# Performance work log

Hardware: AMD Instinct MI355X
Metric: run time of the kernel (lower is better)

Reference implementation:

```python
"""One inference step of a hybrid decoder layer stack (DEPTH layers), run on a prompt group and a sample group that share the same weights.

Per layer: xn = RMSNorm(x). A single combined input projection W_in maps xn to
[B | C | h | q | k | v | gate_conv | gate_attn].
Branch A (short gated conv): u = C*h, y_A = W_conv_out(B * dwconv3(u)), causal depthwise width-3 conv.
Branch B (sliding-window GQA, window 128): 16 query heads and 4 kv heads. Logits get a T5 relative-position
bias (32 log buckets per head, one table shared by all layers) and a learned per-head sink in the softmax
denominator, computed in banded 128-query blocks. y_B = W_attn_out(attn).
Merge: m = sigmoid(gate_conv)*y_A + sigmoid(gate_attn)*y_B, then x = x + W_o(m).
Then x = x + SwiGLU(RMSNorm(x)). Output = final RMSNorm.

Inputs:
  x_prompt   (BATCH, SEQ, D_MODEL)           positions 0..SEQ-1
  x_sample   (DEC_BATCH, DEC_SEQ, D_MODEL)   positions PAST_LEN..PAST_LEN+DEC_SEQ-1
  cache_k    (DEPTH, DEC_BATCH, min(WINDOW,PAST_LEN), N_KV_HEADS, HEAD_DIM)  last window keys
  cache_v    (DEPTH, DEC_BATCH, min(WINDOW,PAST_LEN), N_KV_HEADS, HEAD_DIM)  last window values
  state_conv (DEPTH, DEC_BATCH, CONV_WIDTH-1, D_CONV)  last pre-conv rows u = C*h
  weights (see setup_inputs)
Returns (y_prompt, y_sample, new_k_prompt, new_v_prompt, new_conv_prompt, new_k_sample, new_v_sample, new_conv_sample):
  y_prompt        (BATCH, SEQ, D_MODEL)
  y_sample        (DEC_BATCH, DEC_SEQ, D_MODEL)
  new_k_prompt    (DEPTH, BATCH, min(WINDOW,SEQ), N_KV_HEADS, HEAD_DIM)
  new_v_prompt    (DEPTH, BATCH, min(WINDOW,SEQ), N_KV_HEADS, HEAD_DIM)
  new_conv_prompt (DEPTH, BATCH, CONV_WIDTH-1, D_CONV)
  new_k_sample    (DEPTH, DEC_BATCH, min(WINDOW,PAST_LEN), N_KV_HEADS, HEAD_DIM)  updated window buffer
  new_v_sample    (DEPTH, DEC_BATCH, min(WINDOW,PAST_LEN), N_KV_HEADS, HEAD_DIM)
  new_conv_sample (DEPTH, DEC_BATCH, CONV_WIDTH-1, D_CONV)
"""
import math
import jax, jax.numpy as jnp
from jax import lax

D_MODEL = 2048
BATCH = 4
SEQ = 2048
DEPTH = 1
DEC_BATCH = 128
DEC_SEQ = 8
PAST_LEN = 8192

D_CONV = D_MODEL // 2
CONV_WIDTH = 3
HEAD_DIM = 64
N_HEADS = (D_MODEL // 2) // HEAD_DIM
N_KV_HEADS = N_HEADS // 4
GROUP = N_HEADS // N_KV_HEADS
D_ATTN = N_HEADS * HEAD_DIM
D_KV = N_KV_HEADS * HEAD_DIM
WINDOW = 128
NUM_BUCKETS = 32
MAX_DISTANCE = 128
D_FF = -(-8 * D_MODEL // (3 * 256)) * 256
EPS = 1e-6
SPLIT_SIZES = (D_CONV, D_CONV, D_CONV, D_ATTN, D_KV, D_KV, D_MODEL, D_MODEL)
D_IN_PROJ = 3 * D_CONV + D_ATTN + 2 * D_KV + 2 * D_MODEL


def rms_norm(x, g):
    xf = x.astype(jnp.float32)
    y = xf * lax.rsqrt(jnp.mean(xf * xf, axis=-1, keepdims=True) + EPS)
    return (y * g.astype(jnp.float32)).astype(x.dtype)


def t5_bucket(dist):
    dist = jnp.maximum(dist, 0)
    max_exact = NUM_BUCKETS // 2
    ratio = jnp.log(jnp.maximum(dist, 1).astype(jnp.float32) / max_exact) / math.log(MAX_DISTANCE / max_exact)
    large = max_exact + (ratio * (NUM_BUCKETS - max_exact)).astype(jnp.int32)
    large = jnp.minimum(large, NUM_BUCKETS - 1)
    return jnp.where(dist < max_exact, dist, large)


def window_attend(q, k, v, dist, valid, rel_bias, sinks):
    s = jnp.einsum('...qhgd,...shd->...hgqs', q, k).astype(jnp.float32) * (HEAD_DIM ** -0.5)
    bias = rel_bias.astype(jnp.float32)[t5_bucket(dist)]
    bias = jnp.moveaxis(bias, -1, 0).reshape(N_KV_HEADS, GROUP, dist.shape[0], dist.shape[1])
    s = jnp.where(valid, s + bias, -jnp.inf)
    sink = sinks.astype(jnp.float32).reshape(N_KV_HEADS, GROUP, 1, 1)
    m = jnp.maximum(jnp.max(s, axis=-1, keepdims=True), sink)
    p = jnp.exp(s - m)
    p = p / (jnp.sum(p, axis=-1, keepdims=True) + jnp.exp(sink - m))
    return jnp.einsum('...hgqs,...shd->...qhgd', p.astype(v.dtype), v)


def prompt_attention(q, k, v, rel_bias, sinks):
    b, t = q.shape[0], q.shape[1]
    nb = t // WINDOW
    qb = q.reshape(b, nb, WINDOW, N_KV_HEADS, GROUP, HEAD_DIM)
    kc = k.reshape(b, nb, WINDOW, N_KV_HEADS, HEAD_DIM)
    vc = v.reshape(b, nb, WINDOW, N_KV_HEADS, HEAD_DIM)
    kb = jnp.concatenate([jnp.concatenate([jnp.zeros_like(kc[:, :1]), kc[:, :-1]], axis=1), kc], axis=2)
    vb = jnp.concatenate([jnp.concatenate([jnp.zeros_like(vc[:, :1]), vc[:, :-1]], axis=1), vc], axis=2)
    qi = jnp.arange(WINDOW)[:, None]
    kj = jnp.arange(2 * WINDOW)[None, :]
    dist = qi + WINDOW - kj
    in_win = (dist >= 0) & (dist < WINDOW)
    key_pos = jnp.arange(nb)[:, None, None] * WINDOW - WINDOW + kj[None]
    valid = (in_win[None] & (key_pos >= 0))[:, None, None]
    o = window_attend(qb, kb, vb, dist, valid, rel_bias, sinks)
    return o.reshape(b, t, D_ATTN)


def sample_attention(q, k, v, k_win, v_win, rel_bias, sinks):
    b, t = q.shape[0], q.shape[1]
    wc = k_win.shape[1]
    kf = jnp.concatenate([k_win.astype(k.dtype), k], axis=1)
    vf = jnp.concatenate([v_win.astype(v.dtype), v], axis=1)
    dist = jnp.arange(t)[:, None] + wc - jnp.arange(wc + t)[None, :]
    valid = (dist >= 0) & (dist < WINDOW)
    o = window_attend(q.reshape(b, t, N_KV_HEADS, GROUP, HEAD_DIM), kf, vf, dist, valid, rel_bias, sinks)
    return o.reshape(b, t, D_ATTN), kf[:, -wc:], vf[:, -wc:]


def short_conv(u, prev, w):
    t = u.shape[1]
    full = jnp.concatenate([prev.astype(u.dtype), u], axis=1)
    out = w[0] * full[:, 0:t]
    for j in range(1, CONV_WIDTH):
        out = out + w[j] * full[:, j:j + t]
    return out, full[:, -(CONV_WIDTH - 1):]


def decoder_layer(x, conv_prev, k_win, v_win, rel_bias, w_in, w_conv, w_conv_out, sinks,
                  w_attn_out, w_o, g_mix, g_ffn, w_gate, w_up, w_down):
    b, t = x.shape[0], x.shape[1]
    xn = rms_norm(x, g_mix)
    z = xn @ w_in
    parts = []
    start = 0
    for size in SPLIT_SIZES:
        parts.append(z[..., start:start + size])
        start += size
    b_gate, c_gate, h_conv, q, k, v, gate_c, gate_a = parts
    u = c_gate * h_conv
    if conv_prev is None:
        conv_prev = jnp.zeros((b, CONV_WIDTH - 1, D_CONV), x.dtype)
    conv_out, conv_state = short_conv(u, conv_prev, w_conv)
    y_conv = (b_gate * conv_out) @ w_conv_out
    k = k.reshape(b, t, N_KV_HEADS, HEAD_DIM)
    v = v.reshape(b, t, N_KV_HEADS, HEAD_DIM)
    if k_win is None:
        attn = prompt_attention(q, k, v, rel_bias, sinks)
        wc = min(WINDOW, t)
        k_state, v_state = k[:, t - wc:], v[:, t - wc:]
    else:
        attn, k_state, v_state = sample_attention(q, k, v, k_win, v_win, rel_bias, sinks)
    y_attn = attn @ w_attn_out
    merged = jax.nn.sigmoid(gate_c) * y_conv + jax.nn.sigmoid(gate_a) * y_attn
    h = x + merged @ w_o
    hn = rms_norm(h, g_ffn)
    h = h + (jax.nn.silu(hn @ w_gate) * (hn @ w_up)) @ w_down
    return h, conv_state, k_state, v_state


def setup_inputs(seed: int = 0) -> dict:
    key = jax.random.key(seed)
    ks = jax.random.split(key, 20)
    f32 = jnp.float32
    wc = min(WINDOW, PAST_LEN)

    def nrm(k, shape, scale):
        return jax.random.normal(k, shape, f32) * scale

    return {
        'x_prompt': nrm(ks[0], (BATCH, SEQ, D_MODEL), 1.0),
        'x_sample': nrm(ks[1], (DEC_BATCH, DEC_SEQ, D_MODEL), 1.0),
        'cache_k': nrm(ks[2], (DEPTH, DEC_BATCH, wc, N_KV_HEADS, HEAD_DIM), 1.0),
        'cache_v': nrm(ks[3], (DEPTH, DEC_BATCH, wc, N_KV_HEADS, HEAD_DIM), 1.0),
        'state_conv': nrm(ks[4], (DEPTH, DEC_BATCH, CONV_WIDTH - 1, D_CONV), 1.0),
        'rel_bias': nrm(ks[5], (NUM_BUCKETS, N_HEADS), 0.5),
        'w_in': nrm(ks[6], (DEPTH, D_MODEL, D_IN_PROJ), D_MODEL ** -0.5),
        'w_conv': nrm(ks[7], (DEPTH, CONV_WIDTH, D_CONV), CONV_WIDTH ** -0.5),
        'w_conv_out': nrm(ks[8], (DEPTH, D_CONV, D_MODEL), D_CONV ** -0.5),
        'sinks': nrm(ks[9], (DEPTH, N_HEADS), 0.5),
        'w_attn_out': nrm(ks[10], (DEPTH, D_ATTN, D_MODEL), D_ATTN ** -0.5),
        'w_o': nrm(ks[11], (DEPTH, D_MODEL, D_MODEL), D_MODEL ** -0.5),
        'g_mix': 1.0 + nrm(ks[12], (DEPTH, D_MODEL), 0.02),
        'g_ffn': 1.0 + nrm(ks[13], (DEPTH, D_MODEL), 0.02),
        'w_gate': nrm(ks[14], (DEPTH, D_MODEL, D_FF), D_MODEL ** -0.5),
        'w_up': nrm(ks[15], (DEPTH, D_MODEL, D_FF), D_MODEL ** -0.5),
        'w_down': nrm(ks[16], (DEPTH, D_FF, D_MODEL), D_FF ** -0.5),
        'g_final': 1.0 + nrm(ks[17], (D_MODEL,), 0.02),
    }


def reference(x_prompt, x_sample, cache_k, cache_v, state_conv, rel_bias, w_in, w_conv, w_conv_out,
              sinks, w_attn_out, w_o, g_mix, g_ffn, w_gate, w_up, w_down, g_final):
    hp, hs = x_prompt, x_sample
    kp_l, vp_l, cp_l, ks_l, vs_l, cs_l = [], [], [], [], [], []
    for l in range(DEPTH):
        lw = (w_in[l], w_conv[l], w_conv_out[l], sinks[l], w_attn_out[l], w_o[l],
              g_mix[l], g_ffn[l], w_gate[l], w_up[l], w_down[l])
        hp, cp, kp, vp = decoder_layer(hp, None, None, None, rel_bias, *lw)
        hs, cs, ksm, vsm = decoder_layer(hs, state_conv[l], cache_k[l], cache_v[l], rel_bias, *lw)
        kp_l.append(kp); vp_l.append(vp); cp_l.append(cp)
        ks_l.append(ksm); vs_l.append(vsm); cs_l.append(cs)
    y_prompt = rms_norm(hp, g_final)
    y_sample = rms_norm(hs, g_final)
    return (y_prompt, y_sample, jnp.stack(kp_l), jnp.stack(vp_l), jnp.stack(cp_l),
            jnp.stack(ks_l), jnp.stack(vs_l), jnp.stack(cs_l))
```

## Files before the change

### kernel.hip

```cpp
#include <hip/hip_runtime.h>
#include <cstdio>
#include <cstdint>

#ifndef MK_N_LAUNCHES
#define MK_N_LAUNCHES 1
#endif

#define LAS __attribute__((address_space(3)))
#define GAS __attribute__((address_space(1)))
typedef unsigned short bf16_t;
typedef short bf16x8 __attribute__((ext_vector_type(8)));
typedef float f32x4 __attribute__((ext_vector_type(4)));
typedef unsigned u32x4 __attribute__((ext_vector_type(4)));
typedef unsigned u32x2 __attribute__((ext_vector_type(2)));

constexpr int D = 2048, DC = 1024, DA = 1024, DKV = 256, NIN = 8704, FF = 5632, NGU = 2 * FF;
constexpr int MP = 8192, MS = 1024, M = MP + MS;
constexpr int SEQ = 2048, NBATCH = 4, DBATCH = 128, DSEQ = 8, WIN = 128;
constexpr float EPS = 1e-6f;
constexpr size_t OUT_Y = 0, OUT_KP = (size_t)M * D, OUT_VP = OUT_KP + 131072, OUT_CP = OUT_VP + 131072, OUT_KS = OUT_CP + 8192,
                 OUT_VS = OUT_KS + 4194304, OUT_CS = OUT_VS + 4194304, OUT_END = OUT_CS + 262144;
constexpr size_t MiB = 1u << 20;
constexpr size_t WS_CTL = 0, CTL_ZERO_BYTES = 1 * MiB;
constexpr size_t WS_WIN = 1 * MiB, WS_WC = 35 * MiB, WS_WA = 39 * MiB, WS_WO = 43 * MiB, WS_WGU = 51 * MiB, WS_WD = 95 * MiB;
constexpr size_t WS_XN = 117 * MiB, WS_ACONV = WS_XN, WS_ATT = WS_XN + 18 * MiB;
constexpr size_t WS_BG = 153 * MiB, WS_U = 171 * MiB, WS_Q = 189 * MiB, WS_K = 207 * MiB, WS_V = WS_K + (size_t)M * DKV * 2;
constexpr size_t WS_ACT = WS_XN;
constexpr size_t WS_SG1 = 216 * MiB, WS_SG2 = 252 * MiB;
constexpr size_t WS_END = 288 * MiB;
static_assert(WS_V + (size_t)M * DKV * 2 == 216 * MiB && WS_ACT + (size_t)M * FF * 2 == 216 * MiB, "ws map");
constexpr int CW_BAR = 4096;
constexpr int CW_ROWSS = 32768;

constexpr int RING_BYTES = 131072;
constexpr int LDSCTL_OFF = RING_BYTES, MISC_OFF = LDSCTL_OFF + 320;
constexpr int LDS_BYTES = 147456;
constexpr int NWAVES = 8;

#define LDS_WAIT() asm volatile("s_waitcnt lgkmcnt(0)" ::: "memory")
#define VM_WAIT() asm volatile("s_waitcnt vmcnt(0)" ::: "memory")
typedef float f32x2_t __attribute__((ext_vector_type(2))); typedef __bf16 bf16x2_t __attribute__((ext_vector_type(2)));
__device__ __forceinline__ unsigned cvt_pk_bf16(float lo, float hi) { const f32x2_t v = {lo, hi}; const bf16x2_t b = __builtin_convertvector(v, bf16x2_t); return __builtin_bit_cast(unsigned, b); }
__device__ __forceinline__ float bf_lo(unsigned w) { return __builtin_bit_cast(float, w << 16); }
__device__ __forceinline__ float bf_hi(unsigned w) { return __builtin_bit_cast(float, w & 0xffff0000u); }
__device__ __forceinline__ float fsigmoid(float x) { return __builtin_amdgcn_rcpf(1.0f + __expf(-x)); }
__device__ __forceinline__ float wave_sum(float v) {
#pragma unroll
    for (int o = 1; o < 64; o <<= 1) v += __shfl_xor(v, o);
    return v;
}

namespace pg8 {
constexpr int BM = 256, BK = 64, HALF = 128, HTB = HALF * BK * 2, STAGE_BYTES = 8 * HTB, NXCD = 8, WGM = 8;
__host__ __device__ __forceinline__ int lds_byte(int r, int c) { const int st = (r >> 4) * 2 + (c >> 5), rr = r & 15, cc = c & 31, ob = rr * 64 + cc * 2; return st * 1024 + (ob ^ (((ob >> 9) & 1) << 5)); }
__host__ __device__ __forceinline__ void stage_rc(int b, int& R, int& C) { const int st = b / 1024, sb = b % 1024, swz = sb ^ (((sb >> 9) & 1) << 5); R = (st >> 1) * 16 + swz / 64; C = (st & 1) * 32 + (swz % 64) / 2; }
__host__ __device__ __forceinline__ int perm32(int rho) { const int n = rho >> 4, i = rho & 15; return 8 * (i >> 2) + 4 * n + (i & 3); }

struct Unit { int pm, pn, aux; };
struct OrderMap {
    int nM, nN, nwg, G, c;
    __device__ __forceinline__ void init(int nM_, int nN_, int G_, int c_) { nM = nM_; nN = nN_; nwg = nM * nN; G = G_; c = c_; }
    __device__ __forceinline__ bool tile(int i, int& pm, int& pn) const {
        const long L = (long)i * G + c; if (L >= nwg) return false;
        int wgid = (int)L; { const int q = nwg / NXCD, r = nwg % NXCD, xcd = wgid % NXCD, off = wgid / NXCD; wgid = (xcd < r ? xcd * (q + 1) : r * (q + 1) + (xcd - r) * q) + off; }
        const int nig = WGM * nN, gid = wgid / nig, fm = gid * WGM, gsz = (nM - fm) < WGM ? (nM - fm) : WGM;
        pm = fm + ((wgid % nig) % gsz); pn = (wgid % nig) / gsz; return true;
    }
};
struct SchedG {
    OrderMap o; const char* A; const char* B; size_t tstep;
    __device__ __forceinline__ bool next(int i, Unit& u) const { u.aux = 0; return o.tile(i, u.pm, u.pn); }
    __device__ __forceinline__ const char* a_ptr(const Unit& u) const { return A + (size_t)u.pm * tstep; }
    __device__ __forceinline__ const char* b_ptr(const Unit& u) const { return B + (size_t)u.pn * tstep; }
};
struct SchedMix {
    OrderMap o; const char *A0, *A1, *B0, *B1; size_t tstep;
    __device__ __forceinline__ bool next(int i, Unit& u) const { u.aux = i & 1; return o.tile(i >> 1, u.pm, u.pn); }
    __device__ __forceinline__ const char* a_ptr(const Unit& u) const { return (u.aux ? A1 : A0) + (size_t)u.pm * tstep; }
    __device__ __forceinline__ const char* b_ptr(const Unit& u) const { return (u.aux ? B1 : B0) + (size_t)u.pn * tstep; }
};

template <class Epi, class Sched>
__device__ __forceinline__ void gemm_phase(LAS unsigned char* lds, const int K, const Sched& S, const Epi& E) {
    const int tid = threadIdx.x, wid = __builtin_amdgcn_readfirstlane(tid >> 6), lane = tid & 63, wr = wid >> 2, wc = wid & 3, fr = lane & 15, fq = lane >> 4;
    const int nt = K / BK;
    unsigned voffA[2], voffB[2];
#pragma unroll
    for (int i = 0; i < 2; ++i) { int R, C; stage_rc(tid * 16 + i * 8192, R, C); const int Rb = (R & ~31) + perm32(R & 31);
        voffA[i] = (unsigned)(R * K + C) * 2u; voffB[i] = (unsigned)(Rb * K + C) * 2u; }
    const size_t kstep = (size_t)(BK * 2);
    const size_t hstep = (size_t)HALF * K * 2;
    const unsigned ldsw = (unsigned)wid * 1024u;
    const int aoff = lds_byte(wr * 64 + fr, fq * 8), boff = lds_byte(wc * 32 + fr, fq * 8);
#define PG8_SA(b, h) (((b) * 2 + (h)) * HTB)
#define PG8_SB(b, h) ((4 + (b) * 2 + (h)) * HTB)
#define PG8_STAGE(bufoff, gbase, voff) do { _Pragma("unroll") for (int _i = 0; _i < 2; ++_i) \
        __builtin_amdgcn_global_load_lds((const unsigned*)((const char*)(gbase) + (voff)[_i]), (LAS unsigned*)(lds + (bufoff) + ldsw + _i * 8192), 16, 0, 0); } while (0)
#define PG8_LDA(dst, b, h) do { _Pragma("unroll") for (int m = 0; m < 4; ++m) _Pragma("unroll") for (int k = 0; k < 2; ++k) dst[m][k] = *(const LAS bf16x8*)(lds + PG8_SA(b, h) + aoff + m * 2048 + k * 1024); } while (0)
#define PG8_LDB(dst, b, h) do { _Pragma("unroll") for (int n = 0; n < 2; ++n) _Pragma("unroll") for (int k = 0; k < 2; ++k) dst[n][k] = *(const LAS bf16x8*)(lds + PG8_SB(b, h) + boff + n * 2048 + k * 1024); } while (0)
#define PG8_MMA(ai, bj, At, Bt) do { __builtin_amdgcn_s_setprio(1); _Pragma("unroll") for (int m = 0; m < 4; ++m) _Pragma("unroll") for (int n = 0; n < 2; ++n) _Pragma("unroll") for (int k = 0; k < 2; ++k) \
        acc[ai][bj][m][n] = __builtin_amdgcn_mfma_f32_16x16x32_bf16(Bt[n][k], At[m][k], acc[ai][bj][m][n], 0, 0, 0); __builtin_amdgcn_s_setprio(0); } while (0)
#define PG8_WAIT_V(n) asm volatile("s_waitcnt vmcnt(" #n ")" ::: "memory")
#define PG8_WAIT_L(n) asm volatile("s_waitcnt lgkmcnt(" #n ")" ::: "memory")
#define PG8_BAR __builtin_amdgcn_s_barrier()
#define PG8_SCHED __builtin_amdgcn_sched_barrier(0)
    Unit cur, nxt; int ui = 0;
    if (!S.next(0, cur)) return;
    f32x4 acc[2][2][4][2];
#pragma unroll
    for (int a = 0; a < 2; ++a)
#pragma unroll
        for (int b = 0; b < 2; ++b)
#pragma unroll
            for (int m = 0; m < 4; ++m)
#pragma unroll
                for (int n = 0; n < 2; ++n) acc[a][b][m][n] = (f32x4){0.f, 0.f, 0.f, 0.f};
    bf16x8 At[4][2], B0[2][2], B1[2][2];
    const char* cA = S.a_ptr(cur); const char* cB = S.b_ptr(cur);
    PG8_STAGE(PG8_SB(0, 0), cB, voffB); PG8_STAGE(PG8_SB(0, 1), cB + hstep, voffB); PG8_STAGE(PG8_SA(0, 0), cA, voffA); PG8_STAGE(PG8_SA(0, 1), cA + hstep, voffA);
    if (wr == 1) PG8_BAR;
    PG8_WAIT_V(2); PG8_BAR;
    PG8_STAGE(PG8_SB(1, 0), cB + kstep, voffB); PG8_STAGE(PG8_SA(1, 0), cA + kstep, voffA); PG8_STAGE(PG8_SB(1, 1), cB + hstep + kstep, voffB);
    PG8_WAIT_V(6); PG8_BAR;
    for (;;) {
        const bool has_next = S.next(ui + 1, nxt);
        const char* nA = has_next ? S.a_ptr(nxt) : cA; const char* nB = has_next ? S.b_ptr(nxt) : cB;
        for (int t = 0; t < nt; t += 2) {
            const bool last = (t == nt - 2);
            const char* a1 = cA + (size_t)(t + 1) * kstep;
            const char* a2 = last ? nA : cA + (size_t)(t + 2) * kstep; const char* b2 = last ? nB : cB + (size_t)(t + 2) * kstep;
            const char* a3 = a2 + kstep; const char* b3 = b2 + kstep;
            PG8_LDB(B0, 0, 0); PG8_LDB(B1, 0, 1); PG8_SCHED; PG8_LDA(At, 0, 0); PG8_STAGE(PG8_SA(1, 1), a1 + hstep, voffA);
            PG8_WAIT_V(8); PG8_WAIT_L(0); PG8_BAR; PG8_MMA(0, 0, At, B0); PG8_MMA(0, 1, At, B1); PG8_BAR; PG8_SCHED;
            PG8_LDA(At, 0, 1); PG8_STAGE(PG8_SB(0, 0), b2, voffB); PG8_STAGE(PG8_SB(0, 1), b2 + hstep, voffB); PG8_STAGE(PG8_SA(0, 0), a2, voffA);
            PG8_WAIT_V(8); PG8_WAIT_L(0); PG8_BAR; PG8_MMA(1, 0, At, B0); PG8_MMA(1, 1, At, B1); PG8_BAR; PG8_SCHED;
            PG8_LDB(B0, 1, 0); PG8_LDB(B1, 1, 1); PG8_SCHED; PG8_LDA(At, 1, 0); PG8_STAGE(PG8_SA(0, 1), a2 + hstep, voffA);
            PG8_WAIT_V(8); PG8_WAIT_L(0); PG8_BAR; PG8_MMA(0, 0, At, B0); PG8_MMA(0, 1, At, B1); PG8_BAR; PG8_SCHED;
            PG8_LDA(At, 1, 1); PG8_STAGE(PG8_SB(1, 0), b3, voffB); PG8_STAGE(PG8_SB(1, 1), b3 + hstep, voffB); PG8_STAGE(PG8_SA(1, 0), a3, voffA);
            PG8_WAIT_V(8); PG8_WAIT_L(0); PG8_BAR; PG8_MMA(1, 0, At, B0); PG8_MMA(1, 1, At, B1); PG8_BAR; PG8_SCHED;
        }
        if (wr == 0) PG8_BAR;
        E(acc, cur, wr, wc, fr, fq);
        if (!has_next) break;
        if (!E.keep(cur)) {
#pragma unroll
            for (int a = 0; a < 2; ++a)
#pragma unroll
                for (int b = 0; b < 2; ++b)
#pragma unroll
                    for (int m = 0; m < 4; ++m)
#pragma unroll
                        for (int n = 0; n < 2; ++n) acc[a][b][m][n] = (f32x4){0.f, 0.f, 0.f, 0.f};
        }
        cur = nxt; cA = nA; cB = nB; ++ui;
        if (wr == 1) PG8_BAR;
    }
    PG8_WAIT_V(0);
    PG8_BAR;
#undef PG8_SA
#undef PG8_SB
#undef PG8_STAGE
#undef PG8_LDA
#undef PG8_LDB
#undef PG8_MMA
#undef PG8_WAIT_V
#undef PG8_WAIT_L
#undef PG8_BAR
#undef PG8_SCHED
}

__device__ __forceinline__ u32x4 pack8(const f32x4 v0, const f32x4 v1) { u32x4 w; w.x = cvt_pk_bf16(v0[0], v0[1]); w.y = cvt_pk_bf16(v0[2], v0[3]); w.z = cvt_pk_bf16(v1[0], v1[1]); w.w = cvt_pk_bf16(v1[2], v1[3]); return w; }
__device__ __forceinline__ void unpack8(const u32x4 w, f32x4& v0, f32x4& v1) { v0 = (f32x4){bf_lo(w.x), bf_hi(w.x), bf_lo(w.y), bf_hi(w.y)}; v1 = (f32x4){bf_lo(w.z), bf_hi(w.z), bf_lo(w.w), bf_hi(w.w)}; }

struct EpiIn {
    bf16_t *Bg, *U, *Q, *Kb, *Vb, *SG1, *SG2; float* out;
    __device__ __forceinline__ bool keep(const Unit&) const { return false; }
    __device__ __forceinline__ void operator()(f32x4 (&acc)[2][2][4][2], const Unit& u, int wr, int wc, int fr, int fq) const {
        const int pn = u.pn, row0 = u.pm * BM + wr * 64 + fr, cl = wc * 32 + 8 * fq;
        if (pn >= 4 && pn < 12) {
            const int ch = 128 * (pn - 4) + cl;
#pragma unroll
            for (int ai = 0; ai < 2; ++ai)
#pragma unroll
                for (int m = 0; m < 4; ++m) {
                    const int row = row0 + ai * HALF + m * 16;
                    const f32x4 u0 = acc[ai][0][m][0] * acc[ai][1][m][0], u1 = acc[ai][0][m][1] * acc[ai][1][m][1];
                    *(u32x4*)(U + (size_t)row * DC + ch) = pack8(u0, u1);
                    bool st; size_t idx;
                    if (row < MP) { const int t = row & (SEQ - 1); st = t >= SEQ - 2; idx = OUT_CP + (size_t)((row >> 11) * 2 + (t - (SEQ - 2))) * DC + ch; }
                    else { const int s = row - MP, t = s & 7; st = t >= 6; idx = OUT_CS + (size_t)((s >> 3) * 2 + (t - 6)) * DC + ch; }
                    if (st) { *(f32x4*)(out + idx) = u0; *(f32x4*)(out + idx + 4) = u1; }
                }
            return;
        }
        bf16_t* dst; int ld, col0; float sc = 1.f; bool sig = false; int side = 0;
        if (pn < 4) { dst = Bg; ld = DC; col0 = 256 * pn; }
        else if (pn < 16) { dst = Q; ld = DA; col0 = 256 * (pn - 12); sc = 0.125f; }
        else if (pn == 16) { dst = Kb; ld = DKV; col0 = 0; side = 1; }
        else if (pn == 17) { dst = Vb; ld = DKV; col0 = 0; side = 2; }
        else if (pn < 26) { dst = SG1; ld = D; col0 = 256 * (pn - 18); sig = true; }
        else { dst = SG2; ld = D; col0 = 256 * (pn - 26); sig = true; }
#pragma unroll
        for (int ai = 0; ai < 2; ++ai)
#pragma unroll
            for (int m = 0; m < 4; ++m) {
                const int row = row0 + ai * HALF + m * 16;
                bool st = false; size_t sidx = 0;
                if (side) {
                    if (row < MP) { const int t = row & (SEQ - 1); st = t >= SEQ - WIN; sidx = (side == 1 ? OUT_KP : OUT_VP) + (size_t)((row >> 11) * WIN + (t - (SEQ - WIN))) * DKV; }
                    else { const int s = row - MP; st = true; sidx = (side == 1 ? OUT_KS : OUT_VS) + (size_t)((s >> 3) * WIN + (WIN - DSEQ) + (s & 7)) * DKV; }
                }
#pragma unroll
                for (int bj = 0; bj < 2; ++bj) {
                    f32x4 v0 = acc[ai][bj][m][0], v1 = acc[ai][bj][m][1];
                    if (st) { *(f32x4*)(out + sidx + bj * HALF + cl) = v0; *(f32x4*)(out + sidx + bj * HALF + cl + 4) = v1; }
                    if (sig) {
#pragma unroll
                        for (int j = 0; j < 4; ++j) { v0[j] = fsigmoid(v0[j]); v1[j] = fsigmoid(v1[j]); }
                    } else { v0 = v0 * sc; v1 = v1 * sc; }
                    *(u32x4*)(dst + (size_t)row * ld + col0 + bj * HALF + cl) = pack8(v0, v1);
                }
            }
    }
};
struct EpiMix {
    bf16_t *SG1, *SG2;
    __device__ __forceinline__ bool keep(const Unit& u) const { return u.aux == 0; }
    __device__ __forceinline__ void operator()(f32x4 (&acc)[2][2][4][2], const Unit& u, int wr, int wc, int fr, int fq) const {
        const int row0 = u.pm * BM + wr * 64 + fr, col0 = u.pn * BM + wc * 32 + 8 * fq;
        const bf16_t* g2 = SG2 + (size_t)row0 * D + col0; bf16_t* g1 = SG1 + (size_t)row0 * D + col0;
        if (u.aux == 0) {
#pragma unroll
            for (int s = 0; s < 8; ++s) { const int ai = s >> 2, m = s & 3; const size_t off = (size_t)(ai * HALF + m * 16) * D;
#pragma unroll
                for (int bj = 0; bj < 2; ++bj) {
                    f32x4 a0, a1, c0, c1; unpack8(*(const u32x4*)(g2 + off + bj * HALF), a0, a1); unpack8(*(const u32x4*)(g1 + off + bj * HALF), c0, c1);
#pragma unroll
                    for (int j = 0; j < 4; ++j) { acc[ai][bj][m][0][j] *= c0[j] * __builtin_amdgcn_rcpf(fmaxf(a0[j], 1e-30f)); acc[ai][bj][m][1][j] *= c1[j] * __builtin_amdgcn_rcpf(fmaxf(a1[j], 1e-30f)); }
                } }
        } else {
            u32x4 gv[2][2];
            gv[0][0] = *(const u32x4*)(g2); gv[0][1] = *(const u32x4*)(g2 + HALF);
#pragma unroll
            for (int s = 0; s < 8; ++s) { const int ai = s >> 2, m = s & 3; const size_t off = (size_t)(ai * HALF + m * 16) * D;
                if (s + 1 < 8) { const int ai2 = (s + 1) >> 2, m2 = (s + 1) & 3; const size_t off2 = (size_t)(ai2 * HALF + m2 * 16) * D;
                    gv[(s + 1) & 1][0] = *(const u32x4*)(g2 + off2); gv[(s + 1) & 1][1] = *(const u32x4*)(g2 + off2 + HALF); }
#pragma unroll
                for (int bj = 0; bj < 2; ++bj) { f32x4 a0, a1; unpack8(gv[s & 1][bj], a0, a1);
                    *(u32x4*)(g1 + off + bj * HALF) = pack8(acc[ai][bj][m][0] * a0, acc[ai][bj][m][1] * a1); }
            }
        }
    }
};
struct EpiWo {
    const float *xp, *xs; float* H; bf16_t* HB; float* rowss;
    __device__ __forceinline__ bool keep(const Unit&) const { return false; }
    __device__ __forceinline__ void operator()(f32x4 (&acc)[2][2][4][2], const Unit& u, int wr, int wc, int fr, int fq) const {
        const int row0 = u.pm * BM + wr * 64 + fr, col0 = u.pn * BM + wc * 32 + 8 * fq;
        const float* xb = ((u.pm < MP / BM) ? xp : xs - (size_t)MP * D) + (size_t)row0 * D + col0;
        float* hp = H + (size_t)row0 * D + col0; bf16_t* hb = HB + (size_t)row0 * D + col0; float* rs = rowss + row0;
        f32x4 xv[2][4];
#define WO_LD(s_, buf_) do { const size_t o_ = (size_t)(((s_) >> 2) * HALF + ((s_) & 3) * 16) * D; \
            xv[buf_][0] = *(const f32x4*)(xb + o_); xv[buf_][1] = *(const f32x4*)(xb + o_ + 4); xv[buf_][2] = *(const f32x4*)(xb + o_ + HALF); xv[buf_][3] = *(const f32x4*)(xb + o_ + HALF + 4); } while (0)
        WO_LD(0, 0);
#pragma unroll
        for (int s = 0; s < 8; ++s) { const int ai = s >> 2, m = s & 3; const size_t off = (size_t)(ai * HALF + m * 16) * D;
            if (s + 1 < 8) WO_LD(s + 1, (s + 1) & 1);
            const f32x4 h00 = xv[s & 1][0] + acc[ai][0][m][0], h01 = xv[s & 1][1] + acc[ai][0][m][1], h10 = xv[s & 1][2] + acc[ai][1][m][0], h11 = xv[s & 1][3] + acc[ai][1][m][1];
            *(f32x4*)(hp + off) = h00; *(f32x4*)(hp + off + 4) = h01; *(f32x4*)(hp + off + HALF) = h10; *(f32x4*)(hp + off + HALF + 4) = h11;
            *(u32x4*)(hb + off) = pack8(h00, h01); *(u32x4*)(hb + off + HALF) = pack8(h10, h11);
            float ss = (h00[0] * h00[0] + h00[1] * h00[1]) + (h00[2] * h00[2] + h00[3] * h00[3]) + (h01[0] * h01[0] + h01[1] * h01[1]) + (h01[2] * h01[2] + h01[3] * h01[3])
                     + (h10[0] * h10[0] + h10[1] * h10[1]) + (h10[2] * h10[2] + h10[3] * h10[3]) + (h11[0] * h11[0] + h11[1] * h11[1]) + (h11[2] * h11[2] + h11[3] * h11[3]);
            ss += __shfl_xor(ss, 16); ss += __shfl_xor(ss, 32);
            if (fq == 0) __hip_atomic_fetch_add(rs + ai * HALF + m * 16, ss, __ATOMIC_RELAXED, __HIP_MEMORY_SCOPE_AGENT);
        }
#undef WO_LD
    }
};
struct EpiGU {
    bf16_t* ACT; const float* rowss;
    __device__ __forceinline__ bool keep(const Unit&) const { return false; }
    __device__ __forceinline__ void operator()(f32x4 (&acc)[2][2][4][2], const Unit& u, int wr, int wc, int fr, int fq) const {
        const int row0 = u.pm * BM + wr * 64 + fr, ch = 128 * u.pn + wc * 32 + 8 * fq;
        float rstd[8];
#pragma unroll
        for (int s = 0; s < 8; ++s) rstd[s] = __hip_atomic_load(rowss + row0 + (s >> 2) * HALF + (s & 3) * 16, __ATOMIC_RELAXED, __HIP_MEMORY_SCOPE_AGENT);
#pragma unroll
        for (int s = 0; s < 8; ++s) rstd[s] = __builtin_amdgcn_rsqf(rstd[s] * (1.0f / D) + EPS);
#pragma unroll
        for (int ai = 0; ai < 2; ++ai)
#pragma unroll
            for (int m = 0; m < 4; ++m) {
                const int row = row0 + ai * HALF + m * 16; const float r = rstd[ai * 4 + m];
                f32x4 o[2];
#pragma unroll
                for (int n = 0; n < 2; ++n)
#pragma unroll
                    for (int j = 0; j < 4; ++j) { const float g = acc[ai][0][m][n][j] * r, up = acc[ai][1][m][n][j] * r; o[n][j] = g * fsigmoid(g) * up; }
                *(u32x4*)(ACT + (size_t)row * FF + ch) = pack8(o[0], o[1]);
            }
    }
};
struct EpiDown {
    float* H;
    __device__ __forceinline__ bool keep(const Unit&) const { return false; }
    __device__ __forceinline__ void operator()(f32x4 (&acc)[2][2][4][2], const Unit& u, int wr, int wc, int fr, int fq) const {
        const int row0 = u.pm * BM + wr * 64 + fr, col0 = u.pn * BM + wc * 32 + 8 * fq;
        float* hp = H + (size_t)row0 * D + col0;
        f32x4 xv[2][4];
#define DN_LD(s_, buf_) do { const size_t o_ = (size_t)(((s_) >> 2) * HALF + ((s_) & 3) * 16) * D; \
            xv[buf_][0] = *(const f32x4*)(hp + o_); xv[buf_][1] = *(const f32x4*)(hp + o_ + 4); xv[buf_][2] = *(const f32x4*)(hp + o_ + HALF); xv[buf_][3] = *(const f32x4*)(hp + o_ + HALF + 4); } while (0)
        DN_LD(0, 0);
#pragma unroll
        for (int s = 0; s < 8; ++s) { const int ai = s >> 2, m = s & 3; const size_t off = (size_t)(ai * HALF + m * 16) * D;
            if (s + 1 < 8) DN_LD(s + 1, (s + 1) & 1);
            *(f32x4*)(hp + off) = xv[s & 1][0] + acc[ai][0][m][0]; *(f32x4*)(hp + off + 4) = xv[s & 1][1] + acc[ai][0][m][1];
            *(f32x4*)(hp + off + HALF) = xv[s & 1][2] + acc[ai][1][m][0]; *(f32x4*)(hp + off + HALF + 4) = xv[s & 1][3] + acc[ai][1][m][1];
        }
#undef DN_LD
    }
};
}

#define XB_TMO      128
#define XB_XCNT(j)  (256  + 64 * (j))
#define XB_XSUB(j)  (1280 + 64 * (j))
#define XB_XGEN(j)  (2304 + 64 * (j))
#define XB_TOP      3328
#define XB_TOPGEN   3392
#define XCD_BAR_WORDS 3456
#define XB_SPIN_CAP (1u << 18)
__device__ __forceinline__ unsigned xb_ld(unsigned* p)              { return __hip_atomic_load(p, __ATOMIC_RELAXED, __HIP_MEMORY_SCOPE_AGENT); }
__device__ __forceinline__ unsigned xb_add(unsigned* p, unsigned v) { return __hip_atomic_fetch_add(p, v, __ATOMIC_RELAXED, __HIP_MEMORY_SCOPE_AGENT); }
__device__ __forceinline__ unsigned xb_xcc_id() { return (unsigned)__builtin_amdgcn_s_getreg((3 << 11) | 20) & 0xFu; }
#define XB_SPIN(cond, bar) do { unsigned _sp = 0; while (cond) { __builtin_amdgcn_s_sleep(1); \
    if ((++_sp & 255u) == 0u) { if (xb_ld(&(bar)[XB_TMO])) break; if (_sp > XB_SPIN_CAP) { atomicAdd(&(bar)[XB_TMO], 1u); break; } } } } while (0)
struct XcdBarrier { unsigned* bar; unsigned x; volatile LAS unsigned* st; };
__device__ __forceinline__ XcdBarrier xcd_barrier_post(unsigned* bar, volatile LAS unsigned* st) {
    XcdBarrier b; b.bar = bar; b.x = xb_xcc_id(); b.st = st;
    if (threadIdx.x == 0) (void)xb_add(&bar[XB_XCNT(b.x)], 1u);
    return b;
}
__device__ __forceinline__ void xcd_barrier_complete(unsigned* bar, unsigned x, unsigned& nloc, unsigned& nx) {
    const unsigned G = gridDim.x * gridDim.y * gridDim.z;
    unsigned sum, cnt, mine, sp = 0u;
    for (;;) {
        sum = 0u; cnt = 0u; mine = 0u;
#pragma unroll
        for (unsigned j = 0; j < 16; ++j) { const unsigned c = xb_ld(&bar[XB_XCNT(j)]); sum += c; cnt += (c > 0u) ? 1u : 0u; mine = (j == x) ? c : mine; }
        if (sum == G) break;
        __builtin_amdgcn_s_sleep(1);
        if ((++sp & 255u) == 0u) { if (xb_ld(&bar[XB_TMO])) break; if (sp > XB_SPIN_CAP) { atomicAdd(&bar[XB_TMO], 1u); break; } }
    }
    nloc = mine > 0u ? mine : 1u; nx = cnt > 0u ? cnt : 1u;
}
__device__ __forceinline__ void xcd_barrier(const XcdBarrier& b) {
    asm volatile("s_waitcnt vmcnt(0)" ::: "memory");
    __syncthreads();
    if (threadIdx.x == 0) {
        unsigned* bar = b.bar;
        __builtin_amdgcn_s_waitcnt(0);
        unsigned nloc = b.st[0], nx = b.st[1];
        if (nloc == 0u) { xcd_barrier_complete(bar, b.x, nloc, nx); b.st[0] = nloc; b.st[1] = nx; }
        const unsigned old = xb_add(&bar[XB_XSUB(b.x)], 1u);
        const unsigned gen = old / nloc;
        if (old + 1u == (gen + 1u) * nloc) {
            __builtin_amdgcn_fence(__ATOMIC_RELEASE, "agent");
            asm volatile("s_waitcnt vmcnt(0)" ::: "memory");
            const unsigned og = xb_add(&bar[XB_TOP], 1u);
            const unsigned tg = og / nx;
            if (og + 1u == (tg + 1u) * nx) xb_add(&bar[XB_TOPGEN], 1u);
            else XB_SPIN(xb_ld(&bar[XB_TOPGEN]) == tg, bar);
            __builtin_amdgcn_fence(__ATOMIC_ACQUIRE, "agent");
            xb_add(&bar[XB_XGEN(b.x)], 1u);
            asm volatile("s_waitcnt vmcnt(0)" ::: "memory");
        } else {
            XB_SPIN(xb_ld(&bar[XB_XGEN(b.x)]) == gen, bar);
            __builtin_amdgcn_fence(__ATOMIC_ACQUIRE, "agent");
            asm volatile("s_waitcnt vmcnt(0)" ::: "memory");
        }
    }
    __syncthreads();
}

struct Args {
    const float *x_prompt, *x_sample, *cache_k, *cache_v, *state_conv, *rel_bias, *w_in, *w_conv, *w_conv_out, *sinks, *w_attn_out, *w_o, *g_mix, *g_ffn, *w_gate, *w_up, *w_down, *g_final;
    float* out; unsigned char* ws; int ph_lo, ph_hi;
};
struct Frame { LAS unsigned char* lds; int tid, lane, wave, vcu, G; };

static __device__ const unsigned char T5_BUCKET[128] = {
    0, 1, 2, 3, 4, 5, 6, 7, 8, 9, 10, 11, 12, 13, 14, 15, 16, 16, 16, 17, 17, 18, 18, 18, 19, 19, 19, 20, 20, 20, 20, 21, 21, 21, 21, 22, 22, 22, 22, 22, 23, 23, 23, 23, 23, 23,
    24, 24, 24, 24, 24, 24, 25, 25, 25, 25, 25, 25, 25, 26, 26, 26, 26, 26, 26, 26, 26, 27, 27, 27, 27, 27, 27, 27, 27, 27, 27, 28, 28, 28, 28, 28, 28, 28, 28, 28, 28,
    29, 29, 29, 29, 29, 29, 29, 29, 29, 29, 29, 29, 30, 30, 30, 30, 30, 30, 30, 30, 30, 30, 30, 30, 30, 30, 31, 31, 31, 31, 31, 31, 31, 31, 31, 31, 31, 31, 31, 31, 31};

constexpr int P0_PITCH = 520;
struct P0Item { const float* W; bf16_t* WT; const float* gk; int K, N, k0, n0, dr; };
__device__ __forceinline__ bool p0_decode(const Args& a, unsigned char* ws, int it, P0Item& q) {
    constexpr int T_IN = (D / 128) * (NIN / 128), T_C = (DC / 128) * (D / 128), T_A = T_C, T_O = (D / 128) * (D / 128), T_G = (D / 128) * (FF / 128), T_U = T_G, T_D = (FF / 128) * (D / 128);
    int r = it; q.gk = nullptr;
    if (r < T_IN) { const int nb = NIN / 128; q.W = a.w_in; q.WT = (bf16_t*)(ws + WS_WIN); q.K = D; q.N = NIN; q.k0 = 128 * (r / nb); q.n0 = 128 * (r % nb);
        const int n0 = q.n0; q.dr = n0 < 1024 ? n0 : n0 < 2048 ? 1024 + 2 * (n0 - 1024) : n0 < 3072 ? 1024 + 2 * (n0 - 2048) + 128 : n0; return true; } r -= T_IN;
    if (r < T_C) { const int nb = D / 128; q.W = a.w_conv_out; q.WT = (bf16_t*)(ws + WS_WC); q.K = DC; q.N = D; q.k0 = 128 * (r / nb); q.n0 = 128 * (r % nb); q.dr = q.n0; return true; } r -= T_C;
    if (r < T_A) { const int nb = D / 128; q.W = a.w_attn_out; q.WT = (bf16_t*)(ws + WS_WA); q.K = DA; q.N = D; q.k0 = 128 * (r / nb); q.n0 = 128 * (r % nb); q.dr = q.n0; return true; } r -= T_A;
    if (r < T_O) { const int nb = D / 128; q.W = a.w_o; q.WT = (bf16_t*)(ws + WS_WO); q.K = D; q.N = D; q.k0 = 128 * (r / nb); q.n0 = 128 * (r % nb); q.dr = q.n0; return true; } r -= T_O;
    if (r < T_G) { const int nb = FF / 128; q.W = a.w_gate; q.WT = (bf16_t*)(ws + WS_WGU); q.gk = a.g_ffn; q.K = D; q.N = FF; q.k0 = 128 * (r / nb); q.n0 = 128 * (r % nb); q.dr = 2 * q.n0; return true; } r -= T_G;
    if (r < T_U) { const int nb = FF / 128; q.W = a.w_up; q.WT = (bf16_t*)(ws + WS_WGU); q.gk = a.g_ffn; q.K = D; q.N = FF; q.k0 = 128 * (r / nb); q.n0 = 128 * (r % nb); q.dr = 2 * q.n0 + 128; return true; } r -= T_U;
    if (r < T_D) { const int nb = D / 128; q.W = a.w_down; q.WT = (bf16_t*)(ws + WS_WD); q.K = FF; q.N = D; q.k0 = 128 * (r / nb); q.n0 = 128 * (r % nb); q.dr = q.n0; return true; }
    return false;
}
__device__ __forceinline__ void p0_load(const P0Item& q, int tid, f32x4 (&v)[8]) {
    const int c4 = tid & 31, kr = tid >> 5;
#pragma unroll
    for (int i = 0; i < 4; ++i) { const int k = q.k0 + 2 * (kr + 16 * i); const float* p = q.W + (size_t)k * q.N + q.n0 + 4 * c4;
        v[2 * i] = *(const f32x4*)p; v[2 * i + 1] = *(const f32x4*)(p + q.N);
        if (q.gk) { const float g0 = q.gk[k], g1 = q.gk[k + 1]; v[2 * i] = v[2 * i] * g0; v[2 * i + 1] = v[2 * i + 1] * g1; } }
}
__device__ __forceinline__ void p0_prologue(const Frame& F, const Args& a) {
    unsigned char* ws = a.ws;
    LAS unsigned char* T2 = F.lds;
    const int tid = F.tid;
    constexpr int NITEMS = (D / 128) * (NIN / 128) + 2 * (DC / 128) * (D / 128) + (D / 128) * (D / 128) + 2 * (D / 128) * (FF / 128) + (FF / 128) * (D / 128);
    { float* rs = (float*)((unsigned*)(ws + WS_CTL) + CW_ROWSS); for (int i = F.vcu * (NWAVES * 64) + tid; i < M; i += F.G * (NWAVES * 64)) rs[i] = 0.f; }
    P0Item q, qn; f32x4 v[8];
    int it = F.vcu; bool have = p0_decode(a, ws, it, q);
    if (have) p0_load(q, tid, v);
    while (have) {
        { const int c4 = tid & 31, kr = tid >> 5;
#pragma unroll
          for (int i = 0; i < 4; ++i) { u32x4 w; w.x = cvt_pk_bf16(v[2 * i][0], v[2 * i + 1][0]); w.y = cvt_pk_bf16(v[2 * i][1], v[2 * i + 1][1]); w.z = cvt_pk_bf16(v[2 * i][2], v[2 * i + 1][2]); w.w = cvt_pk_bf16(v[2 * i][3], v[2 * i + 1][3]);
              LAS unsigned char* tp = T2 + (kr + 16 * i) * P0_PITCH + c4 * 16; *(LAS u32x2*)tp = (u32x2){w.x, w.y}; *(LAS u32x2*)(tp + 8) = (u32x2){w.z, w.w}; } }
        __syncthreads();
        it += F.G; const bool hn = p0_decode(a, ws, it, qn);
        if (hn) p0_load(qn, tid, v);
        { const int k8 = tid & 15, nr = tid >> 4;
#pragma unroll
          for (int i = 0; i < 4; ++i) { const int n = nr + 32 * i; LAS const unsigned char* p = T2 + (4 * k8) * P0_PITCH + n * 4;
              u32x4 o; o.x = *(LAS const unsigned*)(p); o.y = *(LAS const unsigned*)(p + P0_PITCH); o.z = *(LAS const unsigned*)(p + 2 * P0_PITCH); o.w = *(LAS const unsigned*)(p + 3 * P0_PITCH);
              *(u32x4*)(q.WT + (size_t)(q.dr + n) * q.K + q.k0 + 8 * k8) = o; } }
        __syncthreads();
        q = qn; have = hn;
    }
    const int gw = F.vcu * NWAVES + F.wave, NGW = F.G * NWAVES;
    bf16_t* XN = (bf16_t*)(ws + WS_XN);
    for (int m = gw; m < M; m += NGW) {
        const float* xrow = (m < MP) ? a.x_prompt + (size_t)m * D : a.x_sample + (size_t)(m - MP) * D;
        const f32x4* xr = (const f32x4*)xrow + F.lane; const f32x4* gr = (const f32x4*)a.g_mix + F.lane;
        f32x4 xv[8]; float s = 0.f;
#pragma unroll
        for (int j = 0; j < 8; ++j) { xv[j] = xr[64 * j]; s += (xv[j][0] * xv[j][0] + xv[j][1] * xv[j][1]) + (xv[j][2] * xv[j][2] + xv[j][3] * xv[j][3]); }
        const float rstd = __builtin_amdgcn_rsqf(wave_sum(s) * (1.0f / D) + EPS);
        u32x2* o8 = (u32x2*)(XN + (size_t)m * D) + F.lane;
#pragma unroll
        for (int j = 0; j < 8; ++j) { const f32x4 g = gr[64 * j]; u32x2 w; w.x = cvt_pk_bf16(xv[j][0] * rstd * g[0], xv[j][1] * rstd * g[1]); w.y = cvt_pk_bf16(xv[j][2] * rstd * g[2], xv[j][3] * rstd * g[3]); o8[64 * j] = w; }
    }
}

constexpr int KIMG_STRIDE = 144, VT_STRIDE = 528;
constexpr int LDS_KIMG = 0, LDS_VT = 256 * KIMG_STRIDE, LDS_LUT = LDS_VT + 64 * VT_STRIDE, LDS_SINK = LDS_LUT + 4 * 128 * 4;
static_assert(LDS_SINK + 16 <= RING_BYTES, "attention LDS");

__device__ __forceinline__ void attn_group(LAS const unsigned char* lds, const int key0, const bf16x8 q0, const bf16x8 q1, const int dist0, const int min_krow, const int hl, bf16_t* outp, const int lane) {
    const int l15 = lane & 15, g = lane >> 4;
    f32x4 s[10];
    LAS const unsigned char* kp = lds + LDS_KIMG + (key0 + l15) * KIMG_STRIDE + g * 16;
#pragma unroll
    for (int T = 0; T < 10; ++T) {
        const bf16x8 k0f = *(LAS const bf16x8*)(kp + T * 16 * KIMG_STRIDE), k1f = *(LAS const bf16x8*)(kp + T * 16 * KIMG_STRIDE + 64);
        f32x4 a = (f32x4){0.f, 0.f, 0.f, 0.f};
        a = __builtin_amdgcn_mfma_f32_16x16x32_bf16(k0f, q0, a, 0, 0, 0);
        a = __builtin_amdgcn_mfma_f32_16x16x32_bf16(k1f, q1, a, 0, 0, 0);
        s[T] = a;
    }
    LAS const float* lut = (LAS const float*)(lds + LDS_LUT) + hl * 128;
    float mx = -INFINITY;
#pragma unroll
    for (int T = 0; T < 10; ++T)
#pragma unroll
        for (int r = 0; r < 4; ++r) {
            const int kk = 16 * T + 4 * g + r, dist = dist0 - kk;
            const bool valid = ((unsigned)dist < 128u) && (key0 + kk >= min_krow);
            const float v = valid ? s[T][r] + lut[dist & 127] : -INFINITY;
            s[T][r] = v; mx = fmaxf(mx, v);
        }
    mx = fmaxf(mx, __shfl_xor(mx, 16)); mx = fmaxf(mx, __shfl_xor(mx, 32));
    const float sink = ((LAS const float*)(lds + LDS_SINK))[hl];
    mx = fmaxf(mx, sink);
    float sum = 0.f;
#pragma unroll
    for (int T = 0; T < 10; ++T)
#pragma unroll
        for (int r = 0; r < 4; ++r) { const float p = __expf(s[T][r] - mx); s[T][r] = p; sum += p; }
    sum += __shfl_xor(sum, 16); sum += __shfl_xor(sum, 32);
    sum += __expf(sink - mx);
    const float inv = 1.0f / sum;
    bf16x8 pf[5];
#pragma unroll
    for (int P = 0; P < 5; ++P) pf[P] = __builtin_bit_cast(bf16x8, pg8::pack8(s[2 * P] * inv, s[2 * P + 1] * inv));
#pragma unroll
    for (int dt = 0; dt < 4; ++dt) {
        f32x4 o = (f32x4){0.f, 0.f, 0.f, 0.f};
        LAS const unsigned char* vp = lds + LDS_VT + (16 * dt + l15) * VT_STRIDE + (key0 + 4 * g) * 2;
#pragma unroll
        for (int P = 0; P < 5; ++P) {
            const u32x2 lo = *(LAS const u32x2*)(vp + 64 * P), hi = *(LAS const u32x2*)(vp + 64 * P + 32);
            const bf16x8 vf = __builtin_bit_cast(bf16x8, (u32x4){lo.x, lo.y, hi.x, hi.y});
            o = __builtin_amdgcn_mfma_f32_16x16x32_bf16(vf, pf[P], o, 0, 0, 0);
        }
        u32x2 w; w.x = cvt_pk_bf16(o[0], o[1]); w.y = cvt_pk_bf16(o[2], o[3]);
        *(u32x2*)(outp + 16 * dt + 4 * g) = w;
    }
}

__device__ __forceinline__ void p2_attention_conv(const Frame& F, const Args& a) {
    unsigned char* ws = a.ws;
    const bf16_t* Qb = (const bf16_t*)(ws + WS_Q); const bf16_t* Kb = (const bf16_t*)(ws + WS_K); const bf16_t* Vb = (const bf16_t*)(ws + WS_V);
    bf16_t* ATT = (bf16_t*)(ws + WS_ATT);
    LAS unsigned char* lds = F.lds;
    const int tid = F.tid, lane = F.lane, wave = F.wave, l15 = lane & 15, g = lane >> 4;
    for (int u = blockIdx.x; u < NBATCH * 16 * 4; u += F.G) {
        const int b = u >> 6, nb = (u >> 2) & 15, kvh = u & 3;
        __syncthreads();
        {
            const int hl = tid >> 7, dist = tid & 127;
            ((LAS float*)(lds + LDS_LUT))[tid] = a.rel_bias[T5_BUCKET[dist] * 16 + kvh * 4 + hl];
            if (tid < 4) ((LAS float*)(lds + LDS_SINK))[tid] = a.sinks[kvh * 4 + tid];
        }
#pragma unroll
        for (int i = 0; i < 4; ++i) {
            const int id = tid + 512 * i, r = id >> 3, c8 = id & 7, t = nb * WIN - WIN + r;
            u32x4 kv = (u32x4){0u, 0u, 0u, 0u}, vv = (u32x4){0u, 0u, 0u, 0u};
            if (t >= 0) { const size_t off = (size_t)(b * SEQ + t) * DKV + kvh * 64 + c8 * 8; kv = *(const u32x4*)(Kb + off); vv = *(const u32x4*)(Vb + off); }
            *(LAS u32x4*)(lds + LDS_KIMG + r * KIMG_STRIDE + c8 * 16) = kv;
            LAS unsigned char* vt = lds + LDS_VT + (c8 * 8) * VT_STRIDE + r * 2;
            *(LAS bf16_t*)(vt + 0 * VT_STRIDE) = (bf16_t)(vv.x & 0xffffu); *(LAS bf16_t*)(vt + 1 * VT_STRIDE) = (bf16_t)(vv.x >> 16);
            *(LAS bf16_t*)(vt + 2 * VT_STRIDE) = (bf16_t)(vv.y & 0xffffu); *(LAS bf16_t*)(vt + 3 * VT_STRIDE) = (bf16_t)(vv.y >> 16);
            *(LAS bf16_t*)(vt + 4 * VT_STRIDE) = (bf16_t)(vv.z & 0xffffu); *(LAS bf16_t*)(vt + 5 * VT_STRIDE) = (bf16_t)(vv.z >> 16);
            *(LAS bf16_t*)(vt + 6 * VT_STRIDE) = (bf16_t)(vv.w & 0xffffu); *(LAS bf16_t*)(vt + 7 * VT_STRIDE) = (bf16_t)(vv.w >> 16);
        }
        __syncthreads();
        const int hl = wave >> 1, head = kvh * 4 + hl;
#pragma unroll 1
        for (int i = 0; i < 4; ++i) {
            const int qg = (wave & 1) * 4 + i, qi0 = 16 * qg, key0 = 16 * (qg & ~1);
            const size_t row = (size_t)b * SEQ + nb * WIN + qi0 + l15;
            const bf16_t* qp = Qb + row * DA + head * 64 + 8 * g;
            const bf16x8 q0 = *(const bf16x8*)qp, q1 = *(const bf16x8*)(qp + 32);
            attn_group(lds, key0, q0, q1, qi0 + l15 + WIN - key0, nb == 0 ? WIN : 0, hl, ATT + row * DA + head * 64, lane);
        }
    }
    for (int u = blockIdx.x; u < DBATCH * 4; u += F.G) {
        const int b = u >> 2, kvh = u & 3;
        __syncthreads();
        {
            const int hl = tid >> 7, dist = tid & 127;
            ((LAS float*)(lds + LDS_LUT))[tid] = a.rel_bias[T5_BUCKET[dist] * 16 + kvh * 4 + hl];
            if (tid < 4) ((LAS float*)(lds + LDS_SINK))[tid] = a.sinks[kvh * 4 + tid];
        }
#pragma unroll
        for (int i = 0; i < 4; ++i) {
            const int id = tid + 512 * i, j = id >> 4, c4 = id & 15;
            const size_t off = ((size_t)(b * WIN + j) * 4 + kvh) * 64 + c4 * 4;
            const f32x4 kf = *(const f32x4*)(a.cache_k + off), vf = *(const f32x4*)(a.cache_v + off);
            if (j >= DSEQ) { const size_t oo = ((size_t)(b * WIN + j - DSEQ) * 4 + kvh) * 64 + c4 * 4; *(f32x4*)(a.out + OUT_KS + oo) = kf; *(f32x4*)(a.out + OUT_VS + oo) = vf; }
            u32x2 kw; kw.x = cvt_pk_bf16(kf[0], kf[1]); kw.y = cvt_pk_bf16(kf[2], kf[3]);
            *(LAS u32x2*)(lds + LDS_KIMG + j * KIMG_STRIDE + c4 * 8) = kw;
            const unsigned v01 = cvt_pk_bf16(vf[0], vf[1]), v23 = cvt_pk_bf16(vf[2], vf[3]);
            LAS unsigned char* vt = lds + LDS_VT + (c4 * 4) * VT_STRIDE + j * 2;
            *(LAS bf16_t*)(vt + 0 * VT_STRIDE) = (bf16_t)(v01 & 0xffffu); *(LAS bf16_t*)(vt + 1 * VT_STRIDE) = (bf16_t)(v01 >> 16);
            *(LAS bf16_t*)(vt + 2 * VT_STRIDE) = (bf16_t)(v23 & 0xffffu); *(LAS bf16_t*)(vt + 3 * VT_STRIDE) = (bf16_t)(v23 >> 16);
        }
        if (tid < 256) {
            const int r = WIN + (tid >> 3), c8 = tid & 7;
            u32x4 kv = (u32x4){0u, 0u, 0u, 0u}, vv = (u32x4){0u, 0u, 0u, 0u};
            if (r < WIN + DSEQ) { const size_t off = (size_t)(MP + b * DSEQ + (r - WIN)) * DKV + kvh * 64 + c8 * 8; kv = *(const u32x4*)(Kb + off); vv = *(const u32x4*)(Vb + off); }
            *(LAS u32x4*)(lds + LDS_KIMG + r * KIMG_STRIDE + c8 * 16) = kv;
            LAS unsigned char* vt = lds + LDS_VT + (c8 * 8) * VT_STRIDE + r * 2;
            *(LAS bf16_t*)(vt + 0 * VT_STRIDE) = (bf16_t)(vv.x & 0xffffu); *(LAS bf16_t*)(vt + 1 * VT_STRIDE) = (bf16_t)(vv.x >> 16);
            *(LAS bf16_t*)(vt + 2 * VT_STRIDE) = (bf16_t)(vv.y & 0xffffu); *(LAS bf16_t*)(vt + 3 * VT_STRIDE) = (bf16_t)(vv.y >> 16);
            *(LAS bf16_t*)(vt + 4 * VT_STRIDE) = (bf16_t)(vv.z & 0xffffu); *(LAS bf16_t*)(vt + 5 * VT_STRIDE) = (bf16_t)(vv.z >> 16);
            *(LAS bf16_t*)(vt + 6 * VT_STRIDE) = (bf16_t)(vv.w & 0xffffu); *(LAS bf16_t*)(vt + 7 * VT_STRIDE) = (bf16_t)(vv.w >> 16);
        }
        __syncthreads();
        if (wave < 2) {
            const int t = l15 & 7, hl = 2 * wave + (l15 >> 3), head = kvh * 4 + hl;
            const size_t row = (size_t)MP + b * DSEQ + t;
            const bf16_t* qp = Qb + row * DA + head * 64 + 8 * g;
            const bf16x8 q0 = *(const bf16x8*)qp, q1 = *(const bf16x8*)(qp + 32);
            attn_group(lds, 0, q0, q1, t + WIN, 0, hl, ATT + row * DA + head * 64, lane);
        }
    }
    __syncthreads();
    {
        const bf16_t* U = (const bf16_t*)(ws + WS_U); const bf16_t* Bg = (const bf16_t*)(ws + WS_BG); bf16_t* AC = (bf16_t*)(ws + WS_ACONV);
        for (int id = blockIdx.x * (NWAVES * 64) + tid; id < M * (DC / 8); id += F.G * (NWAVES * 64)) {
            const int row = id >> 7, c = (id & 127) * 8;
            f32x4 u2a, u2b, u1a, u1b, u0a, u0b, ba, bb;
            pg8::unpack8(*(const u32x4*)(U + (size_t)row * DC + c), u0a, u0b);
            pg8::unpack8(*(const u32x4*)(Bg + (size_t)row * DC + c), ba, bb);
            int t; const float* st = nullptr;
            if (row < MP) t = row & (SEQ - 1); else { const int s = row - MP; t = s & 7; st = a.state_conv + (size_t)(s >> 3) * 2 * DC + c; }
            if (t >= 1) pg8::unpack8(*(const u32x4*)(U + (size_t)(row - 1) * DC + c), u1a, u1b);
            else if (st) { u1a = *(const f32x4*)(st + DC); u1b = *(const f32x4*)(st + DC + 4); }
            else { u1a = (f32x4){0.f, 0.f, 0.f, 0.f}; u1b = u1a; }
            if (t >= 2) pg8::unpack8(*(const u32x4*)(U + (size_t)(row - 2) * DC + c), u2a, u2b);
            else if (st) { const float* p = st + (t == 1 ? DC : 0); u2a = *(const f32x4*)p; u2b = *(const f32x4*)(p + 4); }
            else { u2a = (f32x4){0.f, 0.f, 0.f, 0.f}; u2b = u2a; }
            const f32x4 w0a = *(const f32x4*)(a.w_conv + c), w0b = *(const f32x4*)(a.w_conv + c + 4), w1a = *(const f32x4*)(a.w_conv + DC + c), w1b = *(const f32x4*)(a.w_conv + DC + c + 4),
                        w2a = *(const f32x4*)(a.w_conv + 2 * DC + c), w2b = *(const f32x4*)(a.w_conv + 2 * DC + c + 4);
            const f32x4 oa = ba * (w0a * u2a + w1a * u1a + w2a * u0a), ob = bb * (w0b * u2b + w1b * u1b + w2b * u0b);
            *(u32x4*)(AC + (size_t)row * DC + c) = pg8::pack8(oa, ob);
        }
    }
}

__device__ __forceinline__ void p7_final_norm(const Frame& F, const Args& a) {
    const int gw = F.vcu * NWAVES + F.wave, NGW = F.G * NWAVES;
    for (int m = gw; m < M; m += NGW) {
        f32x4* xr = (f32x4*)(a.out + OUT_Y + (size_t)m * D) + F.lane; const f32x4* gr = (const f32x4*)a.g_final + F.lane;
        f32x4 v[8]; float s = 0.f;
#pragma unroll
        for (int j = 0; j < 8; ++j) { v[j] = xr[64 * j]; s += (v[j][0] * v[j][0] + v[j][1] * v[j][1]) + (v[j][2] * v[j][2] + v[j][3] * v[j][3]); }
        const float rstd = __builtin_amdgcn_rsqf(wave_sum(s) * (1.0f / D) + EPS);
#pragma unroll
        for (int j = 0; j < 8; ++j) xr[64 * j] = v[j] * rstd * gr[64 * j];
    }
}

constexpr int N_PHASES = 8;
__global__ void __launch_bounds__(NWAVES * 64, 2) fwd_kernel(Args args) {
    extern __shared__ __attribute__((aligned(16))) unsigned char lds_raw[];
    Frame F;
    F.lds = (LAS unsigned char*)lds_raw;
    F.tid = threadIdx.x; F.lane = F.tid & 63; F.wave = __builtin_amdgcn_readfirstlane(F.tid >> 6);
    F.G = gridDim.x; { const int bx = blockIdx.x; F.vcu = (F.G % 8 == 0) ? (bx % 8) * (F.G / 8) + bx / 8 : bx; }
    unsigned char* ws = args.ws;
    unsigned* ctl = (unsigned*)(ws + WS_CTL);
    volatile LAS unsigned* MISC = (volatile LAS unsigned*)(F.lds + MISC_OFF);
    for (int u = F.tid; u < (LDS_BYTES - LDSCTL_OFF) / 4; u += NWAVES * 64) ((LAS unsigned*)(F.lds + LDSCTL_OFF))[u] = 0u;
    __syncthreads();
    XcdBarrier bar; bar.bar = ctl + CW_BAR; bar.x = 0; bar.st = nullptr;
    if (MK_N_LAUNCHES == 1) bar = xcd_barrier_post(ctl + CW_BAR, MISC + 8);
    const int lo = args.ph_lo, hi = args.ph_hi;
#define IN(k) (lo <= (k) && (k) < hi)
#define SEAM(k) do { if (IN(k) && IN((k) + 1)) xcd_barrier(bar); } while (0)
    float* rowss = (float*)(ctl + CW_ROWSS);

#ifndef REP0
#define REP0 1
#endif
#ifndef REP2
#define REP2 1
#endif
#ifndef REP5
#define REP5 1
#endif
    if (IN(0)) { for (int rep = 0; rep < REP0; ++rep) { p0_prologue(F, args); SEAM(0); } }
    if (IN(1)) {
        pg8::SchedG S; S.o.init(M / 256, NIN / 256, F.G, (int)blockIdx.x); S.A = (const char*)(ws + WS_XN); S.B = (const char*)(ws + WS_WIN); S.tstep = (size_t)256 * D * 2;
        pg8::EpiIn E{(bf16_t*)(ws + WS_BG), (bf16_t*)(ws + WS_U), (bf16_t*)(ws + WS_Q), (bf16_t*)(ws + WS_K), (bf16_t*)(ws + WS_V), (bf16_t*)(ws + WS_SG1), (bf16_t*)(ws + WS_SG2), args.out};
        pg8::gemm_phase(F.lds, D, S, E);
        SEAM(1);
    }
    if (IN(2)) { for (int rep = 0; rep < REP2; ++rep) { p2_attention_conv(F, args); SEAM(2); } }
    if (IN(3)) {
        pg8::SchedMix S; S.o.init(M / 256, D / 256, F.G, (int)blockIdx.x);
        S.A0 = (const char*)(ws + WS_ACONV); S.A1 = (const char*)(ws + WS_ATT); S.B0 = (const char*)(ws + WS_WC); S.B1 = (const char*)(ws + WS_WA); S.tstep = (size_t)256 * DC * 2;
        pg8::EpiMix E{(bf16_t*)(ws + WS_SG1), (bf16_t*)(ws + WS_SG2)};
        pg8::gemm_phase(F.lds, DC, S, E);
        SEAM(3);
    }
    if (IN(4)) {
        pg8::SchedG S; S.o.init(M / 256, D / 256, F.G, (int)blockIdx.x); S.A = (const char*)(ws + WS_SG1); S.B = (const char*)(ws + WS_WO); S.tstep = (size_t)256 * D * 2;
        pg8::EpiWo E{args.x_prompt, args.x_sample, args.out + OUT_Y, (bf16_t*)(ws + WS_SG2), rowss};
        pg8::gemm_phase(F.lds, D, S, E);
        SEAM(4);
    }
    if (IN(5)) {
        pg8::SchedG S; S.o.init(M / 256, NGU / 256, F.G, (int)blockIdx.x); S.A = (const char*)(ws + WS_SG2); S.B = (const char*)(ws + WS_WGU); S.tstep = (size_t)256 * D * 2;
        pg8::EpiGU E{(bf16_t*)(ws + WS_ACT), rowss};
        for (int rep = 0; rep < REP5; ++rep) { pg8::gemm_phase(F.lds, D, S, E); SEAM(5); }
    }
    if (IN(6)) {
        pg8::SchedG S; S.o.init(M / 256, D / 256, F.G, (int)blockIdx.x); S.A = (const char*)(ws + WS_ACT); S.B = (const char*)(ws + WS_WD); S.tstep = (size_t)256 * FF * 2;
        pg8::EpiDown E{args.out + OUT_Y};
        pg8::gemm_phase(F.lds, FF, S, E);
        SEAM(6);
    }
    if (IN(7)) { p7_final_norm(F, args); }
#undef IN
#undef SEAM
}

extern "C" void kernel_launch(void* const* d_in, const int* in_sizes, int n_in, void* d_out, int out_size, void* d_ws, size_t ws_size, hipStream_t stream) {
    static int grid = 0;
    if (grid == 0) {
        if (n_in != 18 || (size_t)out_size != OUT_END || ws_size < WS_END) { fprintf(stderr, "kernel_launch: unexpected shapes: n_in %d out %d ws %zu (need %zu)\n", n_in, out_size, ws_size, (size_t)WS_END); grid = -1; return; }
        int dev = 0, cus = 0, per_cu = 0;
        if (hipGetDevice(&dev) != hipSuccess || hipDeviceGetAttribute(&cus, hipDeviceAttributeMultiprocessorCount, dev) != hipSuccess) { grid = -1; return; }
        if (hipFuncSetAttribute((const void*)fwd_kernel, hipFuncAttributeMaxDynamicSharedMemorySize, LDS_BYTES) != hipSuccess) { fprintf(stderr, "kernel_launch: hipFuncSetAttribute failed\n"); grid = -1; return; }
        if (hipOccupancyMaxActiveBlocksPerMultiprocessor(&per_cu, (const void*)fwd_kernel, NWAVES * 64, LDS_BYTES) != hipSuccess || per_cu < 1) { fprintf(stderr, "kernel_launch: occupancy query says %d blocks per CU\n", per_cu); per_cu = 1; }
        (void)hipGetLastError();
        grid = cus;
    }
    if (grid < 0) return;
    (void)hipMemsetAsync((char*)d_ws + WS_CTL, 0, CTL_ZERO_BYTES, stream);
    Args a{};
    a.x_prompt = (const float*)d_in[0]; a.x_sample = (const float*)d_in[1]; a.cache_k = (const float*)d_in[2]; a.cache_v = (const float*)d_in[3]; a.state_conv = (const float*)d_in[4];
    a.rel_bias = (const float*)d_in[5]; a.w_in = (const float*)d_in[6]; a.w_conv = (const float*)d_in[7]; a.w_conv_out = (const float*)d_in[8]; a.sinks = (const float*)d_in[9];
    a.w_attn_out = (const float*)d_in[10]; a.w_o = (const float*)d_in[11]; a.g_mix = (const float*)d_in[12]; a.g_ffn = (const float*)d_in[13]; a.w_gate = (const float*)d_in[14];
    a.w_up = (const float*)d_in[15]; a.w_down = (const float*)d_in[16]; a.g_final = (const float*)d_in[17];
    a.out = (float*)d_out; a.ws = (unsigned char*)d_ws;
    if (MK_N_LAUNCHES == 1) {
        a.ph_lo = 0; a.ph_hi = N_PHASES;
        void* kargs[] = {&a};
        hipError_t e = hipLaunchCooperativeKernel((const void*)fwd_kernel, dim3(grid), dim3(NWAVES * 64), kargs, LDS_BYTES, stream);
        if (e != hipSuccess) fprintf(stderr, "kernel_launch: cooperative launch failed: %s (grid %d)\n", hipGetErrorString(e), grid);
    } else {
        for (int p = 0; p < N_PHASES; ++p) {
            a.ph_lo = p; a.ph_hi = p + 1;
            hipLaunchKernelGGL(fwd_kernel, dim3(grid), dim3(NWAVES * 64), LDS_BYTES, stream, a);
        }
    }
}
```

Before: 1.277 ms.

## Stream mix, Wo, gate-up and down GEMMs in one dataflow phase

Folds the four post-attention GEMM phases (mix, W_o, SwiGLU gate-up, down projection) into one streamed persistent schedule. Each 256-row block publishes a counter when its tiles finish, and dependent tiles poll those counters instead of waiting at grid-wide barriers. The down projection is split into two K-halves that write partial sums separately, and the second half is added in the final norm. This is meant to remove three global barriers and the load-imbalance tails between phases. The cost is spin-polling with a timeout fallback, write-through buffer stores, extra workspace, and a more complex, riskier schedule.

```diff
diff --git a/kernel.hip b/kernel.hip
--- a/kernel.hip
+++ b/kernel.hip
@@ -25,12 +25,15 @@
 constexpr size_t WS_WIN = 1 * MiB, WS_WC = 35 * MiB, WS_WA = 39 * MiB, WS_WO = 43 * MiB, WS_WGU = 51 * MiB, WS_WD = 95 * MiB;
 constexpr size_t WS_XN = 117 * MiB, WS_ACONV = WS_XN, WS_ATT = WS_XN + 18 * MiB;
 constexpr size_t WS_BG = 153 * MiB, WS_U = 171 * MiB, WS_Q = 189 * MiB, WS_K = 207 * MiB, WS_V = WS_K + (size_t)M * DKV * 2;
-constexpr size_t WS_ACT = WS_XN;
 constexpr size_t WS_SG1 = 216 * MiB, WS_SG2 = 252 * MiB;
-constexpr size_t WS_END = 288 * MiB;
-static_assert(WS_V + (size_t)M * DKV * 2 == 216 * MiB && WS_ACT + (size_t)M * FF * 2 == 216 * MiB, "ws map");
+constexpr size_t WS_ACT1 = WS_BG;
+constexpr size_t WS_ACT2 = 288 * MiB;
+constexpr size_t WS_END = 288 * MiB + (size_t)14 * 256 * FF * 2;
+static_assert(WS_V + (size_t)M * DKV * 2 == 216 * MiB && WS_ACT1 + (size_t)22 * 256 * FF * 2 <= 216 * MiB, "ws map");
 constexpr int CW_BAR = 4096;
 constexpr int CW_ROWSS = 32768;
+constexpr int CW_CNT = 16384;
+constexpr int CW_TMO = 8;
 
 constexpr int RING_BYTES = 131072;
 constexpr int LDSCTL_OFF = RING_BYTES, MISC_OFF = LDSCTL_OFF + 320;
@@ -223,13 +226,72 @@
             }
     }
 };
-struct EpiMix {
+enum { K_MIX0 = 0, K_MIX1 = 1, K_WO = 2, K_GU = 3, K_DN0 = 4, K_DN1 = 5 };
+struct SU { int kind, pm, pn; };
+struct SParams { const char* a; const char* b; int nt; unsigned pitch2; unsigned* dep; unsigned need; unsigned* pub; };
+struct StreamCtx {
+    const char *ACONV, *ATT, *WC, *WA, *MERGED, *WO, *HB, *WGU, *ACT1, *ACT2, *WD; unsigned* cnt;
+};
+constexpr int ACT_SPLIT_PM = 22;
+constexpr int CNT_MIX = 0, CNT_WO = 1, CNT_GU = 2;
+struct StreamSched {
+    int x, r; StreamCtx c;
+    __device__ __forceinline__ static void tile8(int x, int t, int& pm, int& pn) {
+        if (t < 32) { pm = x + 8 * (t & 3); pn = t >> 2; } else { const int s = 4 * x + (t - 32); pm = 32 + (s >> 3); pn = s & 7; } }
+    __device__ __forceinline__ bool next(int k, SU& u) const {
+        const int nmix = (r < 4) ? 2 : 1;
+        int e, aux = 0;
+        if (k < 2 * nmix) { e = r + 32 * (k >> 1); aux = k & 1; } else e = r + 32 * (k - nmix);
+        if (e >= 342) return false;
+        if (e < 36) { u.kind = aux ? K_MIX1 : K_MIX0; tile8(x, e, u.pm, u.pn); }
+        else if (e < 72) { u.kind = K_WO; tile8(x, e - 36, u.pm, u.pn); }
+        else if (e < 270) { const int q = e - 72; u.kind = K_GU;
+            if (q < 160) { const int w = q & 31; u.pm = x + 8 * (w & 3); u.pn = 8 * (q >> 5) + (w >> 2); }
+            else if (q < 176) { const int w = q - 160; u.pm = x + 8 * (w & 3); u.pn = 40 + (w >> 2); }
+            else { const int sidx = 22 * x + (q - 176); u.pm = 32 + sidx / 44; u.pn = sidx % 44; } }
+        else { const int q = e - 270; u.kind = (q & 1) ? K_DN1 : K_DN0; tile8(x, q >> 1, u.pm, u.pn); }
+        return true;
+    }
+    __device__ __forceinline__ void params(const SU& u, SParams& p) const {
+        p.dep = nullptr; p.need = 0; p.pub = nullptr;
+        switch (u.kind) {
+        case K_MIX0: p.a = c.ACONV + (size_t)u.pm * (256 * DC * 2); p.b = c.WC + (size_t)u.pn * (256 * DC * 2); p.nt = DC / 64; p.pitch2 = DC * 2; break;
+        case K_MIX1: p.a = c.ATT + (size_t)u.pm * (256 * DA * 2); p.b = c.WA + (size_t)u.pn * (256 * DA * 2); p.nt = DA / 64; p.pitch2 = DA * 2; p.pub = c.cnt + (CNT_MIX * 36 + u.pm) * 64; break;
+        case K_WO: p.a = c.MERGED + (size_t)u.pm * (256 * D * 2); p.b = c.WO + (size_t)u.pn * (256 * D * 2); p.nt = D / 64; p.pitch2 = D * 2;
+            p.dep = c.cnt + (CNT_MIX * 36 + u.pm) * 64; p.need = 64; p.pub = c.cnt + (CNT_WO * 36 + u.pm) * 64; break;
+        case K_GU: p.a = c.HB + (size_t)u.pm * (256 * D * 2); p.b = c.WGU + (size_t)u.pn * (256 * D * 2); p.nt = D / 64; p.pitch2 = D * 2;
+            p.dep = c.cnt + (CNT_WO * 36 + u.pm) * 64; p.need = 64; p.pub = c.cnt + (CNT_GU * 36 + u.pm) * 64; break;
+        default: { const int h = (u.kind == K_DN1);
+            p.a = (u.pm < ACT_SPLIT_PM ? c.ACT1 + (size_t)u.pm * (256 * FF * 2) : c.ACT2 + (size_t)(u.pm - ACT_SPLIT_PM) * (256 * FF * 2)) + h * (FF);
+            p.b = c.WD + (size_t)u.pn * (256 * FF * 2) + h * (FF); p.nt = FF / 128; p.pitch2 = FF * 2;
+            p.dep = c.cnt + (CNT_GU * 36 + u.pm) * 64; p.need = 352; } break;
+        }
+    }
+};
+__device__ __forceinline__ bool stream_poll_once(unsigned* dep, unsigned need) {
+    const bool ok = (unsigned)__builtin_amdgcn_readfirstlane(__hip_atomic_load(dep, __ATOMIC_RELAXED, __HIP_MEMORY_SCOPE_AGENT)) >= need;
+    if (ok) { __builtin_amdgcn_fence(__ATOMIC_ACQUIRE, "agent"); asm volatile("s_waitcnt vmcnt(0)" ::: "memory"); }
+    return ok;
+}
+__device__ __forceinline__ void stream_poll_block(unsigned* dep, unsigned need, unsigned* tmo) {
+    unsigned spins = 0;
+    while ((unsigned)__builtin_amdgcn_readfirstlane(__hip_atomic_load(dep, __ATOMIC_RELAXED, __HIP_MEMORY_SCOPE_AGENT)) < need) {
+        __builtin_amdgcn_s_sleep(2);
+        if ((++spins & 1023u) == 0u) { if (__hip_atomic_load(tmo, __ATOMIC_RELAXED, __HIP_MEMORY_SCOPE_AGENT) != 0u) break; if (spins > (1u << 21)) { __hip_atomic_store(tmo, 1u, __ATOMIC_RELAXED, __HIP_MEMORY_SCOPE_AGENT); break; } }
+    }
+    __builtin_amdgcn_fence(__ATOMIC_ACQUIRE, "agent"); asm volatile("s_waitcnt vmcnt(0)" ::: "memory");
+}
+__device__ __forceinline__ __amdgpu_buffer_rsrc_t mk_rsrc(const void* p) { return __builtin_amdgcn_make_buffer_rsrc(const_cast<void*>(p), 0, 0x7fffffff, 0x00020000); }
+__device__ __forceinline__ void st16_wt(__amdgpu_buffer_rsrc_t rs, unsigned off, u32x4 v) { __builtin_amdgcn_raw_buffer_store_b128(v, rs, off, 0, 16); }
+
+struct EpiStream {
     bf16_t *SG1, *SG2;
-    __device__ __forceinline__ bool keep(const Unit& u) const { return u.aux == 0; }
-    __device__ __forceinline__ void operator()(f32x4 (&acc)[2][2][4][2], const Unit& u, int wr, int wc, int fr, int fq) const {
-        const int row0 = u.pm * BM + wr * 64 + fr, col0 = u.pn * BM + wc * 32 + 8 * fq;
-        const bf16_t* g2 = SG2 + (size_t)row0 * D + col0; bf16_t* g1 = SG1 + (size_t)row0 * D + col0;
-        if (u.aux == 0) {
+    const float *xp, *xs; float* H; float* rowss; bf16_t *ACT1, *ACT2;
+    __device__ __forceinline__ bool keep(const SU& u) const { return u.kind == K_MIX0; }
+    __device__ __forceinline__ void operator()(f32x4 (&acc)[2][2][4][2], const SU& u, int wr, int wc, int fr, int fq) const {
+        const int row0 = u.pm * BM + wr * 64 + fr, cl = wc * 32 + 8 * fq;
+        if (u.kind == K_MIX0) {
+            const size_t o0 = (size_t)row0 * D + u.pn * BM + cl; const bf16_t* g2 = SG2 + o0; const bf16_t* g1 = SG1 + o0;
 #pragma unroll
             for (int s = 0; s < 8; ++s) { const int ai = s >> 2, m = s & 3; const size_t off = (size_t)(ai * HALF + m * 16) * D;
 #pragma unroll
@@ -238,88 +300,194 @@
 #pragma unroll
                     for (int j = 0; j < 4; ++j) { acc[ai][bj][m][0][j] *= c0[j] * __builtin_amdgcn_rcpf(fmaxf(a0[j], 1e-30f)); acc[ai][bj][m][1][j] *= c1[j] * __builtin_amdgcn_rcpf(fmaxf(a1[j], 1e-30f)); }
                 } }
-        } else {
+        } else if (u.kind == K_MIX1) {
+            const size_t o0 = (size_t)row0 * D + u.pn * BM + cl; const bf16_t* g2 = SG2 + o0;
+            const __amdgpu_buffer_rsrc_t rs = mk_rsrc(SG1); const unsigned ob = (unsigned)o0 * 2u;
             u32x4 gv[2][2];
             gv[0][0] = *(const u32x4*)(g2); gv[0][1] = *(const u32x4*)(g2 + HALF);
 #pragma unroll
-            for (int s = 0; s < 8; ++s) { const int ai = s >> 2, m = s & 3; const size_t off = (size_t)(ai * HALF + m * 16) * D;
-                if (s + 1 < 8) { const int ai2 = (s + 1) >> 2, m2 = (s + 1) & 3; const size_t off2 = (size_t)(ai2 * HALF + m2 * 16) * D;
+            for (int s = 0; s < 8; ++s) { const int ai = s >> 2, m = s & 3; const unsigned off = (unsigned)(ai * HALF + m * 16) * D;
+                if (s + 1 < 8) { const size_t off2 = (size_t)(((s + 1) >> 2) * HALF + ((s + 1) & 3) * 16) * D;
                     gv[(s + 1) & 1][0] = *(const u32x4*)(g2 + off2); gv[(s + 1) & 1][1] = *(const u32x4*)(g2 + off2 + HALF); }
 #pragma unroll
                 for (int bj = 0; bj < 2; ++bj) { f32x4 a0, a1; unpack8(gv[s & 1][bj], a0, a1);
-                    *(u32x4*)(g1 + off + bj * HALF) = pack8(acc[ai][bj][m][0] * a0, acc[ai][bj][m][1] * a1); }
+                    st16_wt(rs, ob + (off + bj * HALF) * 2u, pack8(acc[ai][bj][m][0] * a0, acc[ai][bj][m][1] * a1)); }
             }
-        }
-    }
-};
-struct EpiWo {
-    const float *xp, *xs; float* H; bf16_t* HB; float* rowss;
-    __device__ __forceinline__ bool keep(const Unit&) const { return false; }
-    __device__ __forceinline__ void operator()(f32x4 (&acc)[2][2][4][2], const Unit& u, int wr, int wc, int fr, int fq) const {
-        const int row0 = u.pm * BM + wr * 64 + fr, col0 = u.pn * BM + wc * 32 + 8 * fq;
-        const float* xb = ((u.pm < MP / BM) ? xp : xs - (size_t)MP * D) + (size_t)row0 * D + col0;
-        float* hp = H + (size_t)row0 * D + col0; bf16_t* hb = HB + (size_t)row0 * D + col0; float* rs = rowss + row0;
-        f32x4 xv[2][4];
+        } else if (u.kind == K_WO) {
+            const size_t o0 = (size_t)row0 * D + u.pn * BM + cl;
+            const float* xb = ((u.pm < MP / BM) ? xp : xs - (size_t)MP * D) + o0;
+            const __amdgpu_buffer_rsrc_t rh = mk_rsrc(H), rb = mk_rsrc(SG2); const unsigned oh = (unsigned)o0 * 4u, obf = (unsigned)o0 * 2u;
+            float* rsum = rowss + row0;
+            f32x4 xv[2][4];
 #define WO_LD(s_, buf_) do { const size_t o_ = (size_t)(((s_) >> 2) * HALF + ((s_) & 3) * 16) * D; \
             xv[buf_][0] = *(const f32x4*)(xb + o_); xv[buf_][1] = *(const f32x4*)(xb + o_ + 4); xv[buf_][2] = *(const f32x4*)(xb + o_ + HALF); xv[buf_][3] = *(const f32x4*)(xb + o_ + HALF + 4); } while (0)
-        WO_LD(0, 0);
-#pragma unroll
-        for (int s = 0; s < 8; ++s) { const int ai = s >> 2, m = s & 3; const size_t off = (size_t)(ai * HALF + m * 16) * D;
-            if (s + 1 < 8) WO_LD(s + 1, (s + 1) & 1);
-            const f32x4 h00 = xv[s & 1][0] + acc[ai][0][m][0], h01 = xv[s & 1][1] + acc[ai][0][m][1], h10 = xv[s & 1][2] + acc[ai][1][m][0], h11 = xv[s & 1][3] + acc[ai][1][m][1];
-            *(f32x4*)(hp + off) = h00; *(f32x4*)(hp + off + 4) = h01; *(f32x4*)(hp + off + HALF) = h10; *(f32x4*)(hp + off + HALF + 4) = h11;
-            *(u32x4*)(hb + off) = pack8(h00, h01); *(u32x4*)(hb + off + HALF) = pack8(h10, h11);
-            float ss = (h00[0] * h00[0] + h00[1] * h00[1]) + (h00[2] * h00[2] + h00[3] * h00[3]) + (h01[0] * h01[0] + h01[1] * h01[1]) + (h01[2] * h01[2] + h01[3] * h01[3])
-                     + (h10[0] * h10[0] + h10[1] * h10[1]) + (h10[2] * h10[2] + h10[3] * h10[3]) + (h11[0] * h11[0] + h11[1] * h11[1]) + (h11[2] * h11[2] + h11[3] * h11[3]);
-            ss += __shfl_xor(ss, 16); ss += __shfl_xor(ss, 32);
-            if (fq == 0) __hip_atomic_fetch_add(rs + ai * HALF + m * 16, ss, __ATOMIC_RELAXED, __HIP_MEMORY_SCOPE_AGENT);
-        }
+            WO_LD(0, 0);
+#pragma unroll
+            for (int s = 0; s < 8; ++s) { const int ai = s >> 2, m = s & 3; const unsigned off = (unsigned)(ai * HALF + m * 16) * D;
+                if (s + 1 < 8) WO_LD(s + 1, (s + 1) & 1);
+                const f32x4 h00 = xv[s & 1][0] + acc[ai][0][m][0], h01 = xv[s & 1][1] + acc[ai][0][m][1], h10 = xv[s & 1][2] + acc[ai][1][m][0], h11 = xv[s & 1][3] + acc[ai][1][m][1];
+                st16_wt(rh, oh + off * 4u, __builtin_bit_cast(u32x4, h00)); st16_wt(rh, oh + off * 4u + 16u, __builtin_bit_cast(u32x4, h01));
+                st16_wt(rh, oh + (off + HALF) * 4u, __builtin_bit_cast(u32x4, h10)); st16_wt(rh, oh + (off + HALF) * 4u + 16u, __builtin_bit_cast(u32x4, h11));
+                st16_wt(rb, obf + off * 2u, pack8(h00, h01)); st16_wt(rb, obf + (off + HALF) * 2u, pack8(h10, h11));
+                float ss = (h00[0] * h00[0] + h00[1] * h00[1]) + (h00[2] * h00[2] + h00[3] * h00[3]) + (h01[0] * h01[0] + h01[1] * h01[1]) + (h01[2] * h01[2] + h01[3] * h01[3])
+                         + (h10[0] * h10[0] + h10[1] * h10[1]) + (h10[2] * h10[2] + h10[3] * h10[3]) + (h11[0] * h11[0] + h11[1] * h11[1]) + (h11[2] * h11[2] + h11[3] * h11[3]);
+                ss += __shfl_xor(ss, 16); ss += __shfl_xor(ss, 32);
+                if (fq == 0) __hip_atomic_fetch_add(rsum + ai * HALF + m * 16, ss, __ATOMIC_RELAXED, __HIP_MEMORY_SCOPE_AGENT);
+            }
 #undef WO_LD
-    }
-};
-struct EpiGU {
-    bf16_t* ACT; const float* rowss;
-    __device__ __forceinline__ bool keep(const Unit&) const { return false; }
-    __device__ __forceinline__ void operator()(f32x4 (&acc)[2][2][4][2], const Unit& u, int wr, int wc, int fr, int fq) const {
-        const int row0 = u.pm * BM + wr * 64 + fr, ch = 128 * u.pn + wc * 32 + 8 * fq;
-        float rstd[8];
-#pragma unroll
-        for (int s = 0; s < 8; ++s) rstd[s] = __hip_atomic_load(rowss + row0 + (s >> 2) * HALF + (s & 3) * 16, __ATOMIC_RELAXED, __HIP_MEMORY_SCOPE_AGENT);
-#pragma unroll
-        for (int s = 0; s < 8; ++s) rstd[s] = __builtin_amdgcn_rsqf(rstd[s] * (1.0f / D) + EPS);
-#pragma unroll
-        for (int ai = 0; ai < 2; ++ai)
-#pragma unroll
-            for (int m = 0; m < 4; ++m) {
-                const int row = row0 + ai * HALF + m * 16; const float r = rstd[ai * 4 + m];
+        } else if (u.kind == K_GU) {
+            const int ch = 128 * u.pn + cl;
+            float rstd[8];
+#pragma unroll
+            for (int s = 0; s < 8; ++s) rstd[s] = __hip_atomic_load(rowss + row0 + (s >> 2) * HALF + (s & 3) * 16, __ATOMIC_RELAXED, __HIP_MEMORY_SCOPE_AGENT);
+#pragma unroll
+            for (int s = 0; s < 8; ++s) rstd[s] = __builtin_amdgcn_rsqf(rstd[s] * (1.0f / D) + EPS);
+            const bool lo = u.pm < ACT_SPLIT_PM;
+            const __amdgpu_buffer_rsrc_t ra = mk_rsrc(lo ? ACT1 : ACT2);
+            const unsigned oa = (unsigned)(((size_t)(row0 - (lo ? 0 : ACT_SPLIT_PM * BM)) * FF + ch) * 2);
+#pragma unroll
+            for (int s = 0; s < 8; ++s) { const int ai = s >> 2, m = s & 3; const float rr = rstd[s];
                 f32x4 o[2];
 #pragma unroll
                 for (int n = 0; n < 2; ++n)
 #pragma unroll
-                    for (int j = 0; j < 4; ++j) { const float g = acc[ai][0][m][n][j] * r, up = acc[ai][1][m][n][j] * r; o[n][j] = g * fsigmoid(g) * up; }
-                *(u32x4*)(ACT + (size_t)row * FF + ch) = pack8(o[0], o[1]);
+                    for (int j = 0; j < 4; ++j) { const float g = acc[ai][0][m][n][j] * rr, up = acc[ai][1][m][n][j] * rr; o[n][j] = g * fsigmoid(g) * up; }
+                st16_wt(ra, oa + (unsigned)(ai * HALF + m * 16) * (FF * 2), pack8(o[0], o[1]));
             }
-    }
-};
-struct EpiDown {
-    float* H;
-    __device__ __forceinline__ bool keep(const Unit&) const { return false; }
-    __device__ __forceinline__ void operator()(f32x4 (&acc)[2][2][4][2], const Unit& u, int wr, int wc, int fr, int fq) const {
-        const int row0 = u.pm * BM + wr * 64 + fr, col0 = u.pn * BM + wc * 32 + 8 * fq;
-        float* hp = H + (size_t)row0 * D + col0;
-        f32x4 xv[2][4];
+        } else if (u.kind == K_DN0) {
+            float* hp = H + (size_t)row0 * D + u.pn * BM + cl;
+            f32x4 xv[2][4];
 #define DN_LD(s_, buf_) do { const size_t o_ = (size_t)(((s_) >> 2) * HALF + ((s_) & 3) * 16) * D; \
             xv[buf_][0] = *(const f32x4*)(hp + o_); xv[buf_][1] = *(const f32x4*)(hp + o_ + 4); xv[buf_][2] = *(const f32x4*)(hp + o_ + HALF); xv[buf_][3] = *(const f32x4*)(hp + o_ + HALF + 4); } while (0)
-        DN_LD(0, 0);
-#pragma unroll
-        for (int s = 0; s < 8; ++s) { const int ai = s >> 2, m = s & 3; const size_t off = (size_t)(ai * HALF + m * 16) * D;
-            if (s + 1 < 8) DN_LD(s + 1, (s + 1) & 1);
-            *(f32x4*)(hp + off) = xv[s & 1][0] + acc[ai][0][m][0]; *(f32x4*)(hp + off + 4) = xv[s & 1][1] + acc[ai][0][m][1];
-            *(f32x4*)(hp + off + HALF) = xv[s & 1][2] + acc[ai][1][m][0]; *(f32x4*)(hp + off + HALF + 4) = xv[s & 1][3] + acc[ai][1][m][1];
-        }
+            DN_LD(0, 0);
+#pragma unroll
+            for (int s = 0; s < 8; ++s) { const int ai = s >> 2, m = s & 3; const size_t off = (size_t)(ai * HALF + m * 16) * D;
+                if (s + 1 < 8) DN_LD(s + 1, (s + 1) & 1);
+                *(f32x4*)(hp + off) = xv[s & 1][0] + acc[ai][0][m][0]; *(f32x4*)(hp + off + 4) = xv[s & 1][1] + acc[ai][0][m][1];
+                *(f32x4*)(hp + off + HALF) = xv[s & 1][2] + acc[ai][1][m][0]; *(f32x4*)(hp + off + HALF + 4) = xv[s & 1][3] + acc[ai][1][m][1];
+            }
 #undef DN_LD
+        } else {
+            bf16_t* pb = SG1 + (size_t)row0 * D + u.pn * BM + cl;
+#pragma unroll
+            for (int s = 0; s < 8; ++s) { const int ai = s >> 2, m = s & 3; const size_t off = (size_t)(ai * HALF + m * 16) * D;
+#pragma unroll
+                for (int bj = 0; bj < 2; ++bj) *(u32x4*)(pb + off + bj * HALF) = pack8(acc[ai][bj][m][0], acc[ai][bj][m][1]); }
+        }
     }
 };
+
+template <class Epi, class Sched>
+__device__ __forceinline__ void gemm_stream(LAS unsigned char* lds, volatile LAS unsigned* flagw, const Sched& S, const Epi& E, unsigned* tmo) {
+    const int tid = threadIdx.x, wid = __builtin_amdgcn_readfirstlane(tid >> 6), lane = tid & 63, wr = wid >> 2, wc = wid & 3, fr = lane & 15, fq = lane >> 4;
+    int R0, C0; stage_rc(tid * 16, R0, C0); const int Rb0 = (R0 & ~31) + perm32(R0 & 31);
+    const size_t kstep = (size_t)(BK * 2);
+    const unsigned ldsw = (unsigned)wid * 1024u;
+    const int aoff = lds_byte(wr * 64 + fr, fq * 8), boff = lds_byte(wc * 32 + fr, fq * 8);
+#define PG8_SA(b, h) (((b) * 2 + (h)) * HTB)
+#define PG8_SB(b, h) ((4 + (b) * 2 + (h)) * HTB)
+#define PG8_STAGE(bufoff, gbase, voff, rstep) do { \
+        __builtin_amdgcn_global_load_lds((const unsigned*)((const char*)(gbase) + (voff)), (LAS unsigned*)(lds + (bufoff) + ldsw), 16, 0, 0); \
+        __builtin_amdgcn_global_load_lds((const unsigned*)((const char*)(gbase) + (rstep) + (voff)), (LAS unsigned*)(lds + (bufoff) + ldsw + 8192), 16, 0, 0); } while (0)
+#define PG8_LDA(dst, b, h) do { _Pragma("unroll") for (int m = 0; m < 4; ++m) _Pragma("unroll") for (int k = 0; k < 2; ++k) dst[m][k] = *(const LAS bf16x8*)(lds + PG8_SA(b, h) + aoff + m * 2048 + k * 1024); } while (0)
+#define PG8_LDB(dst, b, h) do { _Pragma("unroll") for (int n = 0; n < 2; ++n) _Pragma("unroll") for (int k = 0; k < 2; ++k) dst[n][k] = *(const LAS bf16x8*)(lds + PG8_SB(b, h) + boff + n * 2048 + k * 1024); } while (0)
+#define PG8_MMA(ai, bj, At, Bt) do { __builtin_amdgcn_s_setprio(1); _Pragma("unroll") for (int m = 0; m < 4; ++m) _Pragma("unroll") for (int n = 0; n < 2; ++n) _Pragma("unroll") for (int k = 0; k < 2; ++k) \
+        acc[ai][bj][m][n] = __builtin_amdgcn_mfma_f32_16x16x32_bf16(Bt[n][k], At[m][k], acc[ai][bj][m][n], 0, 0, 0); __builtin_amdgcn_s_setprio(0); } while (0)
+#define PG8_WAIT_V(n) asm volatile("s_waitcnt vmcnt(" #n ")" ::: "memory")
+#define PG8_WAIT_L(n) asm volatile("s_waitcnt lgkmcnt(" #n ")" ::: "memory")
+#define PG8_BAR __builtin_amdgcn_s_barrier()
+#define PG8_SCHED __builtin_amdgcn_sched_barrier(0)
+#define PG8_ZERO_ACC() do { _Pragma("unroll") for (int a = 0; a < 2; ++a) _Pragma("unroll") for (int b = 0; b < 2; ++b) _Pragma("unroll") for (int m = 0; m < 4; ++m) _Pragma("unroll") for (int n = 0; n < 2; ++n) acc[a][b][m][n] = (f32x4){0.f, 0.f, 0.f, 0.f}; } while (0)
+    SU cur, nxt; SParams pc, pq; int ui = 0;
+    if (!S.next(0, cur)) return;
+    S.params(cur, pc);
+    f32x4 acc[2][2][4][2];
+    PG8_ZERO_ACC();
+    bf16x8 At[4][2], B0[2][2], B1[2][2];
+    unsigned known0 = 0u, known1 = 0u, known2 = 0u, known3 = 0u;
+#define PG8_KNOWN(idx) ((((idx) < 32 ? known0 : (idx) < 64 ? known1 : (idx) < 96 ? known2 : known3) >> ((idx) & 31)) & 1u)
+#define PG8_SETKNOWN(idx) do { const unsigned b_ = 1u << ((idx) & 31); if ((idx) < 32) known0 |= b_; else if ((idx) < 64) known1 |= b_; else if ((idx) < 96) known2 |= b_; else known3 |= b_; } while (0)
+    for (;;) {
+        if (pc.dep) {
+            const int didx = (int)(pc.dep - S.c.cnt) >> 6;
+            if (!PG8_KNOWN(didx)) {
+                if (wid == 0) stream_poll_block(pc.dep, pc.need, tmo);
+                PG8_BAR;
+                PG8_SETKNOWN(didx);
+            }
+        }
+        const char* cA = pc.a; const char* cB = pc.b; int nt = pc.nt;
+        unsigned vAc = (unsigned)R0 * pc.pitch2 + (unsigned)C0 * 2u, vBc = (unsigned)Rb0 * pc.pitch2 + (unsigned)C0 * 2u;
+        size_t rsc = (size_t)64 * pc.pitch2, hsc = (size_t)HALF * pc.pitch2;
+        unsigned* pend = nullptr;
+        PG8_STAGE(PG8_SB(0, 0), cB, vBc, rsc); PG8_STAGE(PG8_SB(0, 1), cB + hsc, vBc, rsc); PG8_STAGE(PG8_SA(0, 0), cA, vAc, rsc); PG8_STAGE(PG8_SA(0, 1), cA + hsc, vAc, rsc);
+        if (wr == 1) PG8_BAR;
+        PG8_WAIT_V(2); PG8_BAR;
+        PG8_STAGE(PG8_SB(1, 0), cB + kstep, vBc, rsc); PG8_STAGE(PG8_SA(1, 0), cA + kstep, vAc, rsc); PG8_STAGE(PG8_SB(1, 1), cB + hsc + kstep, vBc, rsc);
+        PG8_WAIT_V(6); PG8_BAR;
+        bool has_next, chain;
+        for (;;) {
+            has_next = S.next(ui + 1, nxt);
+            if (has_next) S.params(nxt, pq); else pq = pc;
+            chain = has_next;
+            const char* nA = cA; const char* nB = cB; unsigned vAn = vAc, vBn = vBc; size_t rsn = rsc, hsn = hsc;
+            for (int t = 0; t < nt; t += 2) {
+                const bool last = (t == nt - 2);
+                if (last && has_next) {
+                    if (pq.dep) {
+                        const int didx = (int)(pq.dep - S.c.cnt) >> 6;
+                        if (!PG8_KNOWN(didx)) {
+                            if (wid == 0) { const bool ok = stream_poll_once(pq.dep, pq.need); if (lane == 0) *flagw = ok ? 1u : 0u; asm volatile("s_waitcnt lgkmcnt(0)" ::: "memory"); }
+                            PG8_BAR;
+                            chain = (*flagw != 0u);
+                            if (chain) PG8_SETKNOWN(didx);
+                        }
+                    }
+                    if (chain) { nA = pq.a; nB = pq.b; vAn = (unsigned)R0 * pq.pitch2 + (unsigned)C0 * 2u; vBn = (unsigned)Rb0 * pq.pitch2 + (unsigned)C0 * 2u; rsn = (size_t)64 * pq.pitch2; hsn = (size_t)HALF * pq.pitch2; }
+                }
+                const char* a1 = cA + (size_t)(t + 1) * kstep;
+                const char* a2 = last ? nA : cA + (size_t)(t + 2) * kstep; const char* b2 = last ? nB : cB + (size_t)(t + 2) * kstep;
+                const char* a3 = a2 + kstep; const char* b3 = b2 + kstep;
+                const unsigned vA2 = last ? vAn : vAc, vB2 = last ? vBn : vBc; const size_t rs2 = last ? rsn : rsc, hs2 = last ? hsn : hsc;
+                PG8_LDB(B0, 0, 0); PG8_LDB(B1, 0, 1); PG8_SCHED; PG8_LDA(At, 0, 0); PG8_STAGE(PG8_SA(1, 1), a1 + hsc, vAc, rsc);
+                PG8_WAIT_V(8); PG8_WAIT_L(0); PG8_BAR; PG8_MMA(0, 0, At, B0); PG8_MMA(0, 1, At, B1); PG8_BAR; PG8_SCHED;
+                PG8_LDA(At, 0, 1); PG8_STAGE(PG8_SB(0, 0), b2, vB2, rs2); PG8_STAGE(PG8_SB(0, 1), b2 + hs2, vB2, rs2); PG8_STAGE(PG8_SA(0, 0), a2, vA2, rs2);
+                PG8_WAIT_V(8); PG8_WAIT_L(0); PG8_BAR; PG8_MMA(1, 0, At, B0); PG8_MMA(1, 1, At, B1); PG8_BAR; PG8_SCHED;
+                PG8_LDB(B0, 1, 0); PG8_LDB(B1, 1, 1); PG8_SCHED; PG8_LDA(At, 1, 0); PG8_STAGE(PG8_SA(0, 1), a2 + hs2, vA2, rs2);
+                PG8_WAIT_V(8); PG8_WAIT_L(0); PG8_BAR; PG8_MMA(0, 0, At, B0); PG8_MMA(0, 1, At, B1); PG8_BAR; PG8_SCHED;
+                PG8_LDA(At, 1, 1); PG8_STAGE(PG8_SB(1, 0), b3, vB2, rs2); PG8_STAGE(PG8_SB(1, 1), b3 + hs2, vB2, rs2); PG8_STAGE(PG8_SA(1, 0), a3, vA2, rs2);
+                PG8_WAIT_V(8); PG8_WAIT_L(0); PG8_BAR; PG8_MMA(1, 0, At, B0); PG8_MMA(1, 1, At, B1); PG8_BAR; PG8_SCHED;
+                if (t == 0 && pend) { if (lane == 0) __hip_atomic_fetch_add(pend, 1u, __ATOMIC_RELAXED, __HIP_MEMORY_SCOPE_AGENT); pend = nullptr; }
+            }
+            if (wr == 0) PG8_BAR;
+            E(acc, cur, wr, wc, fr, fq);
+            pend = pc.pub;
+            if (!chain) break;
+            if (!E.keep(cur)) PG8_ZERO_ACC();
+            cur = nxt; pc = pq; cA = nA; cB = nB; nt = pc.nt; vAc = vAn; vBc = vBn; rsc = rsn; hsc = hsn; ++ui;
+            if (wr == 1) PG8_BAR;
+        }
+        PG8_WAIT_V(0);
+        if (pend && lane == 0) __hip_atomic_fetch_add(pend, 1u, __ATOMIC_RELAXED, __HIP_MEMORY_SCOPE_AGENT);
+        PG8_BAR;
+        if (!has_next) break;
+        PG8_ZERO_ACC();
+        cur = nxt; pc = pq; ++ui;
+    }
+#undef PG8_SA
+#undef PG8_SB
+#undef PG8_STAGE
+#undef PG8_LDA
+#undef PG8_LDB
+#undef PG8_MMA
+#undef PG8_WAIT_V
+#undef PG8_WAIT_L
+#undef PG8_BAR
+#undef PG8_SCHED
+#undef PG8_ZERO_ACC
+#undef PG8_KNOWN
+#undef PG8_SETKNOWN
+}
 }
 
 #define XB_TMO      128
@@ -421,7 +589,8 @@
     LAS unsigned char* T2 = F.lds;
     const int tid = F.tid;
     constexpr int NITEMS = (D / 128) * (NIN / 128) + 2 * (DC / 128) * (D / 128) + (D / 128) * (D / 128) + 2 * (D / 128) * (FF / 128) + (FF / 128) * (D / 128);
-    { float* rs = (float*)((unsigned*)(ws + WS_CTL) + CW_ROWSS); for (int i = F.vcu * (NWAVES * 64) + tid; i < M; i += F.G * (NWAVES * 64)) rs[i] = 0.f; }
+    { float* rs = (float*)((unsigned*)(ws + WS_CTL) + CW_ROWSS); for (int i = F.vcu * (NWAVES * 64) + tid; i < M; i += F.G * (NWAVES * 64)) rs[i] = 0.f;
+      if (blockIdx.x == 0 && tid < 3 * 36) ((unsigned*)(ws + WS_CTL))[CW_CNT + tid * 64] = 0u; }
     P0Item q, qn; f32x4 v[8];
     int it = F.vcu; bool have = p0_decode(a, ws, it, q);
     if (have) p0_load(q, tid, v);
@@ -619,15 +788,16 @@
     for (int m = gw; m < M; m += NGW) {
         f32x4* xr = (f32x4*)(a.out + OUT_Y + (size_t)m * D) + F.lane; const f32x4* gr = (const f32x4*)a.g_final + F.lane;
         f32x4 v[8]; float s = 0.f;
-#pragma unroll
-        for (int j = 0; j < 8; ++j) { v[j] = xr[64 * j]; s += (v[j][0] * v[j][0] + v[j][1] * v[j][1]) + (v[j][2] * v[j][2] + v[j][3] * v[j][3]); }
+        const u32x2* pr = (const u32x2*)((const bf16_t*)(a.ws + WS_SG1) + (size_t)m * D) + F.lane;
+#pragma unroll
+        for (int j = 0; j < 8; ++j) { const u32x2 pw = pr[64 * j]; v[j] = xr[64 * j] + (f32x4){bf_lo(pw.x), bf_hi(pw.x), bf_lo(pw.y), bf_hi(pw.y)}; s += (v[j][0] * v[j][0] + v[j][1] * v[j][1]) + (v[j][2] * v[j][2] + v[j][3] * v[j][3]); }
         const float rstd = __builtin_amdgcn_rsqf(wave_sum(s) * (1.0f / D) + EPS);
 #pragma unroll
         for (int j = 0; j < 8; ++j) xr[64 * j] = v[j] * rstd * gr[64 * j];
     }
 }
 
-constexpr int N_PHASES = 8;
+constexpr int N_PHASES = 5;
 __global__ void __launch_bounds__(NWAVES * 64, 2) fwd_kernel(Args args) {
     extern __shared__ __attribute__((aligned(16))) unsigned char lds_raw[];
     Frame F;
@@ -652,9 +822,6 @@
 #ifndef REP2
 #define REP2 1
 #endif
-#ifndef REP5
-#define REP5 1
-#endif
     if (IN(0)) { for (int rep = 0; rep < REP0; ++rep) { p0_prologue(F, args); SEAM(0); } }
     if (IN(1)) {
         pg8::SchedG S; S.o.init(M / 256, NIN / 256, F.G, (int)blockIdx.x); S.A = (const char*)(ws + WS_XN); S.B = (const char*)(ws + WS_WIN); S.tstep = (size_t)256 * D * 2;
@@ -664,30 +831,15 @@
     }
     if (IN(2)) { for (int rep = 0; rep < REP2; ++rep) { p2_attention_conv(F, args); SEAM(2); } }
     if (IN(3)) {
-        pg8::SchedMix S; S.o.init(M / 256, D / 256, F.G, (int)blockIdx.x);
-        S.A0 = (const char*)(ws + WS_ACONV); S.A1 = (const char*)(ws + WS_ATT); S.B0 = (const char*)(ws + WS_WC); S.B1 = (const char*)(ws + WS_WA); S.tstep = (size_t)256 * DC * 2;
-        pg8::EpiMix E{(bf16_t*)(ws + WS_SG1), (bf16_t*)(ws + WS_SG2)};
-        pg8::gemm_phase(F.lds, DC, S, E);
+        pg8::StreamSched S; S.x = F.vcu >> 5; S.r = F.vcu & 31;
+        S.c.ACONV = (const char*)(ws + WS_ACONV); S.c.ATT = (const char*)(ws + WS_ATT); S.c.WC = (const char*)(ws + WS_WC); S.c.WA = (const char*)(ws + WS_WA);
+        S.c.MERGED = (const char*)(ws + WS_SG1); S.c.WO = (const char*)(ws + WS_WO); S.c.HB = (const char*)(ws + WS_SG2); S.c.WGU = (const char*)(ws + WS_WGU);
+        S.c.ACT1 = (const char*)(ws + WS_ACT1); S.c.ACT2 = (const char*)(ws + WS_ACT2); S.c.WD = (const char*)(ws + WS_WD); S.c.cnt = ctl + CW_CNT;
+        pg8::EpiStream E{(bf16_t*)(ws + WS_SG1), (bf16_t*)(ws + WS_SG2), args.x_prompt, args.x_sample, args.out + OUT_Y, rowss, (bf16_t*)(ws + WS_ACT1), (bf16_t*)(ws + WS_ACT2)};
+        pg8::gemm_stream(F.lds, MISC + 16, S, E, ctl + CW_TMO);
         SEAM(3);
     }
-    if (IN(4)) {
-        pg8::SchedG S; S.o.init(M / 256, D / 256, F.G, (int)blockIdx.x); S.A = (const char*)(ws + WS_SG1); S.B = (const char*)(ws + WS_WO); S.tstep = (size_t)256 * D * 2;
-        pg8::EpiWo E{args.x_prompt, args.x_sample, args.out + OUT_Y, (bf16_t*)(ws + WS_SG2), rowss};
-        pg8::gemm_phase(F.lds, D, S, E);
-        SEAM(4);
-    }
-    if (IN(5)) {
-        pg8::SchedG S; S.o.init(M / 256, NGU / 256, F.G, (int)blockIdx.x); S.A = (const char*)(ws + WS_SG2); S.B = (const char*)(ws + WS_WGU); S.tstep = (size_t)256 * D * 2;
-        pg8::EpiGU E{(bf16_t*)(ws + WS_ACT), rowss};
-        for (int rep = 0; rep < REP5; ++rep) { pg8::gemm_phase(F.lds, D, S, E); SEAM(5); }
-    }
-    if (IN(6)) {
-        pg8::SchedG S; S.o.init(M / 256, D / 256, F.G, (int)blockIdx.x); S.A = (const char*)(ws + WS_ACT); S.B = (const char*)(ws + WS_WD); S.tstep = (size_t)256 * FF * 2;
-        pg8::EpiDown E{args.out + OUT_Y};
-        pg8::gemm_phase(F.lds, FF, S, E);
-        SEAM(6);
-    }
-    if (IN(7)) { p7_final_norm(F, args); }
+    if (IN(4)) { p7_final_norm(F, args); }
 #undef IN
 #undef SEAM
 }
```

New measurement: 1.220 ms. 1.05x faster.
